# Performance work log

Hardware: AMD Instinct MI355X
Metric: run time of the kernel (lower is better)

## Reference

```python
"""Two layers of a hybrid diffusion / flow-matching backbone over latent tokens.

Each layer has one adaLN-modulated mixing sub-layer made of three parallel head groups:
  A) short gated convolution (width 3), B) windowed GQA with sink logit and 2-D axial rotary,
  C) Conformer convolution module.
All three read the same normalised input through ONE combined input projection and write
through ONE output projection. A squared-ReLU MLP follows.
Context tokens form an un-noised prefix that uses the same weights, is modulated by c_ctx,
and only reads context tokens. Latent queries attend to their window plus all context keys.

Inputs:  x (BATCH, SEQ, D_MODEL), c (BATCH, D_MODEL), ctx (BATCH, CTX_LEN, D_MODEL), c_ctx (D_MODEL,)
         plus per-layer parameters stacked on a leading DEPTH axis.
Output:  latent stream (BATCH, SEQ, D_MODEL).
"""
import jax, jax.numpy as jnp
from jax import lax

D_MODEL = 1024
BATCH = 2
SEQ = 16384
DEPTH = 2

GRID_W = 64
CTX_LEN = 256
HEAD_DIM = 64
N_HEADS = 8
N_KV_HEADS = 2
D_ATTN = N_HEADS * HEAD_DIM
D_CONV_A = 256
D_CONF = 256
D_MIX = D_CONV_A + D_ATTN + D_CONF
SHORT_CONV_W = 3
CONF_CONV_W = 31
WINDOW = 128
BLOCK = 128
D_FF = 4 * D_MODEL
ROPE_BASE = 10000.0
EPS = 1e-6
NEG_INF = -1e30

OFF_Q = 3 * D_CONV_A
OFF_K = OFF_Q + D_ATTN
OFF_V = OFF_K + N_KV_HEADS * HEAD_DIM
OFF_C = OFF_V + N_KV_HEADS * HEAD_DIM
D_IN = OFF_C + 2 * D_CONF


def rms_norm(x, g):
    x32 = x.astype(jnp.float32)
    y = x32 * lax.rsqrt(jnp.mean(x32 * x32, axis=-1, keepdims=True) + EPS)
    return y.astype(x.dtype) * g


def layer_norm(x, g, b):
    x32 = x.astype(jnp.float32)
    mu = jnp.mean(x32, axis=-1, keepdims=True)
    xc = x32 - mu
    y = xc * lax.rsqrt(jnp.mean(xc * xc, axis=-1, keepdims=True) + EPS)
    return y.astype(x.dtype) * g + b


def modulate(h, shift, scale):
    return h * (1 + scale) + shift


def heads(t, n):
    return t.reshape(t.shape[:-1] + (n, HEAD_DIM))


def depthwise_conv(x, w, b=None):
    """Centred depthwise convolution over positions. x (B, L, C), w (K, C)."""
    k = w.shape[0]
    y = lax.conv_general_dilated(
        x, w[:, None, :], window_strides=(1,), padding=[(k // 2, k // 2)],
        dimension_numbers=('NWC', 'WIO', 'NWC'), feature_group_count=x.shape[-1])
    return y if b is None else y + b


def axial_rope(t, row, col):
    """2-D axial rotary: first half of head dims rotated by row, second half by column.
    t (B, S, H, HEAD_DIM); row, col (S,)."""
    d_axis = HEAD_DIM // 2
    half = d_axis // 2
    inv_freq = ROPE_BASE ** (-jnp.arange(0, d_axis, 2, dtype=jnp.float32) / d_axis)

    def rot(u, pos):
        ang = pos.astype(jnp.float32)[:, None] * inv_freq[None, :]
        cos = jnp.cos(ang)[None, :, None, :].astype(u.dtype)
        sin = jnp.sin(ang)[None, :, None, :].astype(u.dtype)
        u1, u2 = u[..., :half], u[..., half:]
        return jnp.concatenate([u1 * cos - u2 * sin, u1 * sin + u2 * cos], axis=-1)

    return jnp.concatenate([rot(t[..., :d_axis], row), rot(t[..., d_axis:], col)], axis=-1)


def window_attention(q, k, v, kc, vc, sink):
    """Latent queries: one softmax over windowed latent keys + all context keys + sink.
    q (B, S, H, dh); k, v (B, S, KVH, dh); kc, vc (B, CTX, KVH, dh); sink (H,)."""
    B, S, H, dh = q.shape
    KVH = k.shape[2]
    G = H // KVH
    nb = S // BLOCK
    n_ctx = kc.shape[1]
    scale = dh ** -0.5
    qb = q.reshape(B, nb, BLOCK, KVH, G, dh)

    def band(t):
        tp = jnp.pad(t, ((0, 0), (BLOCK, BLOCK), (0, 0), (0, 0))).reshape(B, nb + 2, BLOCK, KVH, dh)
        return jnp.concatenate([tp[:, :-2], tp[:, 1:-1], tp[:, 2:]], axis=2)

    kw, vw = band(k), band(v)
    s_loc = jnp.einsum('bnqkgd,bnskd->bnkgqs', qb, kw).astype(jnp.float32) * scale
    qi = jnp.arange(BLOCK)
    si = jnp.arange(3 * BLOCK)
    rel = si[None, :] - BLOCK - qi[:, None]
    kpos = jnp.arange(nb)[:, None] * BLOCK - BLOCK + si[None, :]
    valid = (jnp.abs(rel) <= WINDOW)[None] & ((kpos >= 0) & (kpos < S))[:, None, :]
    s_loc = jnp.where(valid[None, :, None, None], s_loc, NEG_INF)
    s_ctx = jnp.einsum('bnqkgd,bckd->bnkgqc', qb, kc).astype(jnp.float32) * scale
    sink_col = jnp.broadcast_to(sink.astype(jnp.float32).reshape(1, 1, KVH, G, 1, 1),
                                s_loc.shape[:-1] + (1,))
    p = jax.nn.softmax(jnp.concatenate([s_loc, s_ctx, sink_col], axis=-1), axis=-1).astype(v.dtype)
    n_loc = 3 * BLOCK
    o = (jnp.einsum('bnkgqs,bnskd->bnqkgd', p[..., :n_loc], vw)
         + jnp.einsum('bnkgqc,bckd->bnqkgd', p[..., n_loc:n_loc + n_ctx], vc))
    return o.reshape(B, S, H * dh)


def context_attention(q, k, v, sink):
    """Context queries attend to all context keys + sink. q (B, C, H, dh); k, v (B, C, KVH, dh)."""
    B, C, H, dh = q.shape
    KVH = k.shape[2]
    G = H // KVH
    qg = q.reshape(B, C, KVH, G, dh)
    s = jnp.einsum('bqkgd,bckd->bkgqc', qg, k).astype(jnp.float32) * (dh ** -0.5)
    sink_col = jnp.broadcast_to(sink.astype(jnp.float32).reshape(1, KVH, G, 1, 1), s.shape[:-1] + (1,))
    p = jax.nn.softmax(jnp.concatenate([s, sink_col], axis=-1), axis=-1).astype(v.dtype)
    o = jnp.einsum('bkgqc,bckd->bqkgd', p[..., :-1], v)
    return o.reshape(B, C, H * dh)


def short_conv_mix(u, w):
    """Short gated conv: B * conv3(C * x_in); u (..., 3*D_CONV_A)."""
    x_in, b_gate, c_gate = jnp.split(u, 3, axis=-1)
    return b_gate * depthwise_conv(c_gate * x_in, w)


def conformer_conv(u, w, b, g, beta):
    """Conformer conv module: GLU -> depthwise conv (31) -> LayerNorm over channels -> swish."""
    val, gate = jnp.split(u, 2, axis=-1)
    y = depthwise_conv(val * jax.nn.sigmoid(gate), w, b)
    return jax.nn.silu(layer_norm(y, g, beta))


def sq_relu_mlp(h, w1, w2):
    return jnp.square(jax.nn.relu(h @ w1)) @ w2


def setup_inputs(seed: int = 0) -> dict:
    key = jax.random.key(seed)
    ks = jax.random.split(key, 24)
    L = DEPTH

    def nrm(k, shape, s):
        return jax.random.normal(k, shape, jnp.float32) * s

    return {
        "x": nrm(ks[0], (BATCH, SEQ, D_MODEL), 1.0),
        "c": nrm(ks[1], (BATCH, D_MODEL), 1.0),
        "ctx": nrm(ks[2], (BATCH, CTX_LEN, D_MODEL), 1.0),
        "c_ctx": nrm(ks[3], (D_MODEL,), 1.0),
        "w_mod": nrm(ks[4], (L, D_MODEL, 6 * D_MODEL), 0.5 * D_MODEL ** -0.5),
        "b_mod": nrm(ks[5], (L, 6 * D_MODEL), 0.02),
        "norm1_g": 1.0 + nrm(ks[6], (L, D_MODEL), 0.05),
        "w_in": nrm(ks[7], (L, D_MODEL, D_IN), D_MODEL ** -0.5),
        "conv_a_w": nrm(ks[8], (L, SHORT_CONV_W, D_CONV_A), SHORT_CONV_W ** -0.5),
        "q_norm_g": 1.0 + nrm(ks[9], (L, HEAD_DIM), 0.05),
        "k_norm_g": 1.0 + nrm(ks[10], (L, HEAD_DIM), 0.05),
        "attn_sink": nrm(ks[11], (L, N_HEADS), 0.5),
        "conv_c_w": nrm(ks[12], (L, CONF_CONV_W, D_CONF), CONF_CONV_W ** -0.5),
        "conv_c_b": nrm(ks[13], (L, D_CONF), 0.02),
        "ln_c_g": 1.0 + nrm(ks[14], (L, D_CONF), 0.05),
        "ln_c_b": nrm(ks[15], (L, D_CONF), 0.02),
        "w_out": nrm(ks[16], (L, D_MIX, D_MODEL), D_MIX ** -0.5),
        "norm2_g": 1.0 + nrm(ks[17], (L, D_MODEL), 0.05),
        "w_mlp1": nrm(ks[18], (L, D_MODEL, D_FF), D_MODEL ** -0.5),
        "w_mlp2": nrm(ks[19], (L, D_FF, D_MODEL), D_FF ** -0.5),
    }


def reference(x, c, ctx, c_ctx, w_mod, b_mod, norm1_g, w_in, conv_a_w, q_norm_g, k_norm_g,
              attn_sink, conv_c_w, conv_c_b, ln_c_g, ln_c_b, w_out, norm2_g, w_mlp1, w_mlp2):
    S = x.shape[1]
    ROWS = S // GRID_W
    row = jnp.repeat(jnp.arange(ROWS, dtype=jnp.int32), GRID_W)
    col = jnp.tile(jnp.arange(GRID_W, dtype=jnp.int32), ROWS)
    xc = ctx
    silu_c = jax.nn.silu(c)
    silu_cc = jax.nn.silu(c_ctx)

    for i in range(DEPTH):
        last = i == DEPTH - 1
        mod_l = (silu_c @ w_mod[i] + b_mod[i])[:, None, :]
        sh1, sc1, g1, sh2, sc2, g2 = jnp.split(mod_l, 6, axis=-1)
        mod_c = silu_cc @ w_mod[i] + b_mod[i]
        csh1, csc1, cg1, csh2, csc2, cg2 = jnp.split(mod_c, 6, axis=-1)

        hc = modulate(rms_norm(xc, norm1_g[i]), csh1, csc1)
        if last:
            uc_kv = hc @ w_in[i][:, OFF_K:OFF_C]
            kc_raw, vc_raw = uc_kv[..., :OFF_V - OFF_K], uc_kv[..., OFF_V - OFF_K:]
        else:
            uc = hc @ w_in[i]
            kc_raw, vc_raw = uc[..., OFF_K:OFF_V], uc[..., OFF_V:OFF_C]
        kc = rms_norm(heads(kc_raw, N_KV_HEADS), k_norm_g[i])
        vc = heads(vc_raw, N_KV_HEADS)

        h = modulate(rms_norm(x, norm1_g[i]), sh1, sc1)
        u = h @ w_in[i]
        q = axial_rope(rms_norm(heads(u[..., OFF_Q:OFF_K], N_HEADS), q_norm_g[i]), row, col)
        k = axial_rope(rms_norm(heads(u[..., OFF_K:OFF_V], N_KV_HEADS), k_norm_g[i]), row, col)
        v = heads(u[..., OFF_V:OFF_C], N_KV_HEADS)
        y = jnp.concatenate([
            short_conv_mix(u[..., :OFF_Q], conv_a_w[i]),
            window_attention(q, k, v, kc, vc, attn_sink[i]),
            conformer_conv(u[..., OFF_C:], conv_c_w[i], conv_c_b[i], ln_c_g[i], ln_c_b[i]),
        ], axis=-1)
        x = x + g1 * (y @ w_out[i])
        x = x + g2 * sq_relu_mlp(modulate(rms_norm(x, norm2_g[i]), sh2, sc2), w_mlp1[i], w_mlp2[i])

        if not last:
            qc = rms_norm(heads(uc[..., OFF_Q:OFF_K], N_HEADS), q_norm_g[i])
            yc = jnp.concatenate([
                short_conv_mix(uc[..., :OFF_Q], conv_a_w[i]),
                context_attention(qc, kc, vc, attn_sink[i]),
                conformer_conv(uc[..., OFF_C:], conv_c_w[i], conv_c_b[i], ln_c_g[i], ln_c_b[i]),
            ], axis=-1)
            xc = xc + cg1 * (yc @ w_out[i])
            xc = xc + cg2 * sq_relu_mlp(modulate(rms_norm(xc, norm2_g[i]), csh2, csc2),
                                        w_mlp1[i], w_mlp2[i])
    return x
```

## Files before the change

### kernel.hip

```cpp
#include <hip/hip_runtime.h>
#include <cstdio>
#include <cstdint>

template <int K> __device__ __forceinline__ float xlane_f(float v) {
    return __builtin_bit_cast(float, __builtin_amdgcn_ds_swizzle(__builtin_bit_cast(int, v), (K << 10) | 0x1F));
}
__device__ __forceinline__ float xadd32(float v) { const unsigned b = __float_as_uint(v); auto r = __builtin_amdgcn_permlane32_swap(b, b, false, false); const unsigned r0 = r[0], r1 = r[1]; return __uint_as_float(r0) + __uint_as_float(r1); }
__device__ __forceinline__ float xmax32(float v) { const unsigned b = __float_as_uint(v); auto r = __builtin_amdgcn_permlane32_swap(b, b, false, false); const unsigned r0 = r[0], r1 = r[1]; return fmaxf(__uint_as_float(r0), __uint_as_float(r1)); }
__device__ __forceinline__ float xget32(float v, bool upper) { const unsigned b = __float_as_uint(v); auto r = __builtin_amdgcn_permlane32_swap(b, b, false, false); const unsigned r0 = r[0], r1 = r[1]; return __uint_as_float(upper ? r0 : r1); }
template <int K> __device__ __forceinline__ float xadd(float v) { if constexpr (K == 32) return xadd32(v); else return v + xlane_f<K>(v); }
template <int K> __device__ __forceinline__ float xmaxk(float v) { if constexpr (K == 32) return xmax32(v); else return fmaxf(v, xlane_f<K>(v)); }

#ifndef REP_MIX
#define REP_MIX 1
#endif
#ifndef REP_ATT
#define REP_ATT 1
#endif
#ifndef REP_CONV
#define REP_CONV 1
#endif
#ifndef REP_P01
#define REP_P01 1
#endif
#ifndef REP_G0
#define REP_G0 1
#endif
#ifndef REP_G4
#define REP_G4 1
#endif
#ifndef REP_G2
#define REP_G2 1
#endif
#ifndef REP_G5
#define REP_G5 1
#endif
#ifndef REP_QK
#define REP_QK 1
#endif
#ifndef MK_PER_PHASE
#define MK_PER_PHASE 0
#endif

namespace pg8 {
#define PG8_LAS __attribute__((address_space(3)))
typedef unsigned short bf16_t;
typedef short bf16x8 __attribute__((ext_vector_type(8)));
typedef float f32x4 __attribute__((ext_vector_type(4)));
typedef unsigned u32x4 __attribute__((ext_vector_type(4)));
constexpr int BM = 256, BK = 64, HALF = 128, HTB = HALF * BK * 2, STAGE_BYTES = 8 * HTB, NXCD = 8, WGM = 8;

__host__ __device__ __forceinline__ int lds_byte(int r, int c) { return r * 128 + ((((c >> 3) ^ (r & 7)) << 4) | ((c & 7) * 2)); }
__host__ __device__ __forceinline__ void stage_rc(int b, int& R, int& C) { R = b >> 7; C = ((((b >> 4) & 7) ^ (R & 7)) << 3); }
__host__ __device__ __forceinline__ int perm32(int rho) { const int n = rho >> 4, i = rho & 15; return 8 * (i >> 2) + 4 * n + (i & 3); }

struct Unit { int pm, pn; };
struct Gemm { const bf16_t* A; const bf16_t* Bt; int M, N, K; size_t bvar; int lda = 0; size_t apanel = 0; };
__host__ __device__ __forceinline__ int variant_of(int pm) { return pm < 64 ? 0 : (pm < 128 ? 1 : 2); }

struct StaticOrder {
    int nM, nN, nwg, G, c;
    __host__ __device__ void init(int M, int N, int G_, int c_) { nM = M / BM; nN = N / BM; nwg = nM * nN; G = G_; c = c_; }
    __host__ __device__ bool next(int i, Unit& u) const {
        const long L = (long)i * G + c; if (L >= nwg) return false;
        int wgid = (int)L; { const int q = nwg / NXCD, r = nwg % NXCD, xcd = wgid % NXCD, off = wgid / NXCD; wgid = (xcd < r ? xcd * (q + 1) : r * (q + 1) + (xcd - r) * q) + off; }
        const int nig = WGM * nN, gid = wgid / nig, fm = gid * WGM, gsz = (nM - fm) < WGM ? (nM - fm) : WGM;
        u.pm = fm + ((wgid % nig) % gsz); u.pn = (wgid % nig) / gsz; return true;
    }
    __device__ __forceinline__ void a_ready(const Unit&) const {}
    __device__ __forceinline__ void done(const Unit&) const {}
};

__device__ __forceinline__ unsigned cvt_pk_bf16(float lo, float hi) { unsigned r; asm volatile("v_cvt_pk_bf16_f32 %0, %1, %2" : "=v"(r) : "v"(lo), "v"(hi)); return r; }

#define PG8_EPI_BAR() do { asm volatile("s_waitcnt lgkmcnt(0)" ::: "memory"); __builtin_amdgcn_s_barrier(); asm volatile("" ::: "memory"); } while (0)

struct EpiTabs { PG8_LAS int* US; PG8_LAS float* RS; PG8_LAS float* BT; PG8_LAS float* S1; PG8_LAS float* B1; };
template <class Sched> __device__ __forceinline__ void epi_tables(const Sched& S, const float* stat, const float* bias, int bias_vstride, int N, float eps, const EpiTabs& T) {
    int tid_ = threadIdx.x; asm volatile("" : "+v"(tid_)); const int tid = tid_;
    Unit u; S.next(0, u);
    const int v0 = variant_of(u.pm);
    int pm0 = -1, pm1 = -1, pm2 = -1, pm3 = -1, nslot = 0;
#pragma unroll 1
    for (int i = 0; i < 64; ++i) {
        if (!S.next(i, u)) break;
        int sl = 255;
        if (variant_of(u.pm) == v0) {
            if (u.pm == pm0) sl = 0; else if (u.pm == pm1) sl = 1; else if (u.pm == pm2) sl = 2; else if (u.pm == pm3) sl = 3;
            else if (nslot < 4) { sl = nslot; if (nslot == 0) pm0 = u.pm; else if (nslot == 1) pm1 = u.pm; else if (nslot == 2) pm2 = u.pm; else pm3 = u.pm; ++nslot; }
        }
        if (tid == 0) T.US[i] = sl;
    }
#pragma unroll 1
    for (int k = 0; k < nslot; ++k) { const int pm = k == 0 ? pm0 : (k == 1 ? pm1 : (k == 2 ? pm2 : pm3));
        if (tid < 256) { const f32x4 p = *(const f32x4*)(stat + (size_t)(pm * BM + tid) * 4); T.RS[k * 256 + tid] = 1.0f / sqrtf(((p[0] + p[1]) + (p[2] + p[3])) * (1.0f / 1024.0f) + eps); } }
    for (int idx = tid; idx < N / 4; idx += 512) *(PG8_LAS f32x4*)(T.BT + 4 * idx) = *(const f32x4*)(bias + (size_t)v0 * bias_vstride + 4 * idx);
    PG8_EPI_BAR();
}
__device__ __forceinline__ void epi_lookup(const EpiTabs& T, int ui, const Unit& u, const float* stat, const float* bias, int bias_vstride, float eps, const PG8_LAS float*& rsp, const PG8_LAS float*& btp) {
    const int slot = __builtin_amdgcn_readfirstlane(T.US[ui < 64 ? ui : 63]);
    if (ui < 64 && slot != 255) { rsp = T.RS + slot * 256; btp = T.BT + u.pn * BM; }
    else {
        int tid = threadIdx.x; asm volatile("" : "+v"(tid));
        if (tid < 256) { const f32x4 p = *(const f32x4*)(stat + (size_t)(u.pm * BM + tid) * 4); T.S1[tid] = 1.0f / sqrtf(((p[0] + p[1]) + (p[2] + p[3])) * (1.0f / 1024.0f) + eps); }
        else if (tid < 320) *(PG8_LAS f32x4*)(T.B1 + 4 * (tid - 256)) = *(const f32x4*)(bias + (size_t)variant_of(u.pm) * bias_vstride + u.pn * BM + 4 * (tid - 256));
        PG8_EPI_BAR();
        rsp = T.S1; btp = T.B1;
    }
}

template <int ACT> struct EpiNormAct {
    static constexpr bool PERM = true, AFTER_DRAIN = false;
    bf16_t* O; int ldc; const float* stat; const float* bias; int bias_vstride; int N; EpiTabs T; float eps; size_t opanel = 0;
    template <class Sched> __device__ __forceinline__ void prepare(const Sched& S) const { epi_tables(S, stat, bias, bias_vstride, N, eps, T); }
    __device__ __forceinline__ void operator()(const f32x4 (&acc)[2][2][4][2], const Unit& u, int wr, int wc, int fr, int fq, int ui) const {
        const PG8_LAS float* rsp; const PG8_LAS float* btp; epi_lookup(T, ui, u, stat, bias, bias_vstride, eps, rsp, btp);
        const int col0 = u.pn * BM + wc * 64 + 8 * fq;
        int bo = wc * 64 + 8 * fq, ro = wr * 64 + fr; asm volatile("" : "+v"(bo), "+v"(ro));
        f32x4 bv[2][2];
#pragma unroll
        for (int bj = 0; bj < 2; ++bj)
#pragma unroll
            for (int n = 0; n < 2; ++n) bv[bj][n] = *(const PG8_LAS f32x4*)(btp + bo + bj * 32 + 4 * n);
#pragma unroll
        for (int ai = 0; ai < 2; ++ai)
#pragma unroll
            for (int m = 0; m < 4; ++m) { const int rl = ai * HALF + wr * 64 + m * 16 + fr; const float rs = rsp[ro + ai * HALF + m * 16];
                bf16_t* rowp = O + (size_t)(u.pm * BM + rl) * ldc + (opanel ? (size_t)(col0 / ldc) * opanel + (col0 % ldc) : (size_t)col0);
#pragma unroll
                for (int bj = 0; bj < 2; ++bj) { f32x4 v0 = acc[ai][bj][m][0] * rs + bv[bj][0], v1 = acc[ai][bj][m][1] * rs + bv[bj][1];
                    if (ACT == 1) {
#pragma unroll
                        for (int e = 0; e < 4; ++e) { const float a = fmaxf(v0[e], 0.f), b = fmaxf(v1[e], 0.f); v0[e] = a * a; v1[e] = b * b; } }
                    u32x4 w; w.x = cvt_pk_bf16(v0[0], v0[1]); w.y = cvt_pk_bf16(v0[2], v0[3]); w.z = cvt_pk_bf16(v1[0], v1[1]); w.w = cvt_pk_bf16(v1[2], v1[3]);
                    *(u32x4*)(rowp + bj * 32) = w; } }
    }
};

struct EpiIn {
    static constexpr bool PERM = true, AFTER_DRAIN = false;
    bf16_t* U; const float* stat; const float* bias; const float* qg; const float* kg; const float* rope; EpiTabs T; PG8_LAS float* RT; float eps, qscale;
    template <class Sched> __device__ __forceinline__ void prepare(const Sched& S) const {
        int tid_ = threadIdx.x; asm volatile("" : "+v"(tid_));
        *(PG8_LAS f32x4*)(T.BT + 2048 + 4 * tid_) = *(const f32x4*)(rope + 4 * tid_);
        Unit u;
#pragma unroll 1
        for (int i = 0; i < 16; ++i) { if (!S.next(i, u)) break;
            if (tid_ < 128) RT[i * 128 + tid_] = rope[(size_t)((((u.pm * BM) & 16383) >> 6) + (tid_ >> 5)) * 32 + (tid_ & 31)]; }
        epi_tables(S, stat, bias, 2048, 2048, eps, T); }
    __device__ __forceinline__ void operator()(const f32x4 (&acc)[2][2][4][2], const Unit& u, int wr, int wc, int fr, int fq, int ui) const {
        const PG8_LAS float* S; const PG8_LAS float* btp; epi_lookup(T, ui, u, stat, bias, 2048, eps, S, btp);
        const int col0 = u.pn * BM + wc * 64 + 8 * fq;
        int bo = wc * 64 + 8 * fq, ro = wr * 64 + fr; asm volatile("" : "+v"(bo), "+v"(ro)); const PG8_LAS float* const Sr = S + ro;
        f32x4 bv[2][2];
#pragma unroll
        for (int bj = 0; bj < 2; ++bj)
#pragma unroll
            for (int n = 0; n < 2; ++n) bv[bj][n] = *(const PG8_LAS f32x4*)(btp + bo + bj * 32 + 4 * n);
        const bool head = (u.pn == 3 || u.pn == 4 || (u.pn == 5 && wc < 2));
        if (!head) {
#pragma unroll
            for (int ai = 0; ai < 2; ++ai)
#pragma unroll
                for (int m = 0; m < 4; ++m) { const int rl = ai * HALF + wr * 64 + m * 16 + fr; const float rs = Sr[ai * HALF + m * 16];
                    bf16_t* rowp = U + (size_t)(u.pm * BM + rl) * 2048 + col0;
#pragma unroll
                    for (int bj = 0; bj < 2; ++bj) { const f32x4 v0 = acc[ai][bj][m][0] * rs + bv[bj][0], v1 = acc[ai][bj][m][1] * rs + bv[bj][1];
                        u32x4 w; w.x = cvt_pk_bf16(v0[0], v0[1]); w.y = cvt_pk_bf16(v0[2], v0[3]); w.z = cvt_pk_bf16(v1[0], v1[1]); w.w = cvt_pk_bf16(v1[2], v1[3]);
                        *(u32x4*)(rowp + bj * 32) = w; } }
            return;
        }
        const bool isk = (u.pn == 5);
        const float* gsrc = (isk ? kg : qg) + 8 * fq; const float gmul = isk ? 1.0f : qscale;
        float gl[2][8];
#pragma unroll
        for (int bj = 0; bj < 2; ++bj)
#pragma unroll
            for (int j = 0; j < 8; ++j) gl[bj][j] = gsrc[32 * bj + j] * gmul;
        const bool upper = (fq & 2) != 0;
        int cto = 2048 + fr * 32 + 16 * (fq & 1), rto = (ui < 16 ? ui : 0) * 128 + wr * 32 + 16 * (fq & 1); asm volatile("" : "+v"(cto), "+v"(rto));
        const PG8_LAS float* const ctb = T.BT + cto; const PG8_LAS float* const rtb = RT + rto;
#pragma unroll
        for (int ai = 0; ai < 2; ++ai) {
            f32x4 q0, q1, q2, q3;
            if (ui < 16) { const PG8_LAS f32x4* rp = (const PG8_LAS f32x4*)(rtb + ai * 64); q0 = rp[0]; q1 = rp[1]; q2 = rp[2]; q3 = rp[3]; }
            else { const f32x4* rp = (const f32x4*)(rope + (size_t)((((u.pm * BM + ai * HALF + wr * 64) & 16383) >> 6) * 16 + 8 * (fq & 1)) * 2); q0 = rp[0]; q1 = rp[1]; q2 = rp[2]; q3 = rp[3]; }
            const float csr[8] = {q0[0], q0[2], q1[0], q1[2], q2[0], q2[2], q3[0], q3[2]}, snr[8] = {q0[1], q0[3], q1[1], q1[3], q2[1], q2[3], q3[1], q3[3]};
#pragma unroll
            for (int m = 0; m < 4; ++m) { const int rl = ai * HALF + wr * 64 + m * 16 + fr; const float rs = Sr[ai * HALF + m * 16]; const int row = u.pm * BM + rl;
                const PG8_LAS f32x4* cp = (const PG8_LAS f32x4*)(ctb + m * 16 * 32);
                const f32x4 c0 = cp[0], c1 = cp[1], c2 = cp[2], c3 = cp[3];
                const float csc[8] = {c0[0], c0[2], c1[0], c1[2], c2[0], c2[2], c3[0], c3[2]}, snc[8] = {c0[1], c0[3], c1[1], c1[3], c2[1], c2[3], c3[1], c3[3]};
                float ss = 0.f;
#pragma unroll
                for (int bj = 0; bj < 2; ++bj) { const f32x4 v0 = acc[ai][bj][m][0] * rs + bv[bj][0], v1 = acc[ai][bj][m][1] * rs + bv[bj][1];
                    ss += (v0[0] * v0[0] + v0[1] * v0[1]) + (v0[2] * v0[2] + v0[3] * v0[3]) + (v1[0] * v1[0] + v1[1] * v1[1]) + (v1[2] * v1[2] + v1[3] * v1[3]); }
                ss = xadd<16>(ss); ss = xadd<32>(ss);
                const float rn = __builtin_amdgcn_rsqf(ss * (1.0f / 64.0f) + eps);
                bf16_t* rowp = U + (size_t)row * 2048 + col0;
#pragma unroll
                for (int bj = 0; bj < 2; ++bj) { const f32x4 v0 = acc[ai][bj][m][0] * rs + bv[bj][0], v1 = acc[ai][bj][m][1] * rs + bv[bj][1];
                    float x[8] = {v0[0], v0[1], v0[2], v0[3], v1[0], v1[1], v1[2], v1[3]};
#pragma unroll
                    for (int j = 0; j < 8; ++j) { const float xv = x[j] * rn * gl[bj][j]; const float pv = xget32(xv, upper);
                        const float cs = bj ? csc[j] : csr[j], sn = bj ? snc[j] : snr[j];
                        x[j] = upper ? (pv * sn + xv * cs) : (xv * cs - pv * sn); }
                    u32x4 w; w.x = cvt_pk_bf16(x[0], x[1]); w.y = cvt_pk_bf16(x[2], x[3]); w.z = cvt_pk_bf16(x[4], x[5]); w.w = cvt_pk_bf16(x[6], x[7]);
                    *(u32x4*)(rowp + bj * 32) = w; } }
        }
    }
};

template <bool FINAL> struct EpiRes {
    static constexpr bool PERM = true, AFTER_DRAIN = false;
    const bf16_t* xb; bf16_t* xbo; float* out; const float* gate; int gate_vstride; float* stat_out; PG8_LAS float* P;
    template <class Sched> __device__ __forceinline__ void prepare(const Sched&) const {}
    __device__ __forceinline__ void operator()(const f32x4 (&acc)[2][2][4][2], const Unit& u, int wr, int wc, int fr, int fq, int) const {
        int tid_ = threadIdx.x; asm volatile("" : "+v"(tid_)); const int tid = tid_;
        const bf16_t* xbp = xb + (size_t)u.pm * BM * 1024; bf16_t* xop = xbo + (size_t)u.pm * BM * 1024;
        float* op = out + (size_t)u.pm * BM * 1024;
        const int col0 = u.pn * BM + wc * 64 + 8 * fq;
        int lo_ = (wr * 64 + fr) * 1024 + wc * 64 + 8 * fq; asm volatile("" : "+v"(lo_));
        const unsigned lo = (unsigned)lo_ + (unsigned)(u.pn * BM);
        const float* gp = gate + (size_t)variant_of(u.pm) * gate_vstride + col0;
        f32x4 gv[2][2];
#pragma unroll
        for (int bj = 0; bj < 2; ++bj)
#pragma unroll
            for (int n = 0; n < 2; ++n) gv[bj][n] = *(const f32x4*)(gp + bj * 32 + 4 * n);
#pragma unroll
        for (int ai = 0; ai < 2; ++ai) {
            u32x4 xr[4][2];
#pragma unroll
            for (int m = 0; m < 4; ++m)
#pragma unroll
                for (int bj = 0; bj < 2; ++bj) xr[m][bj] = *(const u32x4*)(xbp + (lo + (unsigned)((ai * HALF + m * 16) * 1024 + bj * 32)));
#pragma unroll
            for (int m = 0; m < 4; ++m) { const int rl = ai * HALF + wr * 64 + m * 16 + fr; const unsigned off = lo + (unsigned)((ai * HALF + m * 16) * 1024); float ss = 0.f;
#pragma unroll
                for (int bj = 0; bj < 2; ++bj) {
                    const u32x4 xi = xr[m][bj];
                    const f32x4 a0 = (f32x4){__uint_as_float(xi.x << 16), __uint_as_float(xi.x & 0xffff0000u), __uint_as_float(xi.y << 16), __uint_as_float(xi.y & 0xffff0000u)};
                    const f32x4 a1 = (f32x4){__uint_as_float(xi.z << 16), __uint_as_float(xi.z & 0xffff0000u), __uint_as_float(xi.w << 16), __uint_as_float(xi.w & 0xffff0000u)};
                    const f32x4 o0 = a0 + gv[bj][0] * acc[ai][bj][m][0], o1 = a1 + gv[bj][1] * acc[ai][bj][m][1];
                    if (FINAL) { *(f32x4*)(op + off + bj * 32) = o0; *(f32x4*)(op + off + bj * 32 + 4) = o1; }
                    else {
                        u32x4 w; w.x = cvt_pk_bf16(o0[0], o0[1]); w.y = cvt_pk_bf16(o0[2], o0[3]); w.z = cvt_pk_bf16(o1[0], o1[1]); w.w = cvt_pk_bf16(o1[2], o1[3]);
                        *(u32x4*)(xop + off + bj * 32) = w;
                        ss += (o0[0] * o0[0] + o0[1] * o0[1]) + (o0[2] * o0[2] + o0[3] * o0[3]) + (o1[0] * o1[0] + o1[1] * o1[1]) + (o1[2] * o1[2] + o1[3] * o1[3]); } }
                if (!FINAL) { ss = xadd<16>(ss); ss = xadd<32>(ss); if (fq == 0) P[rl * 4 + wc] = ss; } }
        }
        if (!FINAL) {
            PG8_EPI_BAR();
            if (tid < 256) { const f32x4 p = *(const PG8_LAS f32x4*)(P + tid * 4); stat_out[(size_t)(u.pm * BM + tid) * 4 + u.pn] = (p[0] + p[1]) + (p[2] + p[3]); }
        }
    }
};

template <class Epi, class Sched, bool ALIGN_EPI = false, bool SP2 = false>
__device__ __forceinline__ void gemm_phase(PG8_LAS unsigned char* lds, const Gemm g, const Sched& S, const Epi& E) {
    int tid_ = threadIdx.x; asm volatile("" : "+v"(tid_));
    const int tid = tid_, wid = __builtin_amdgcn_readfirstlane(tid >> 6), lane = tid & 63, wr = wid >> 2, wc = wid & 3, fr = lane & 15, fq = lane >> 4;
    const int K = g.K, nt = K / BK, lda = g.lda ? g.lda : g.K, ktpp = g.apanel ? lda / BK : nt; const size_t apan = g.apanel;
    unsigned voffA[2], voffB[2];
#pragma unroll
    for (int i = 0; i < 2; ++i) { int R, C; stage_rc(tid * 16 + i * 8192, R, C); const int Rb = Epi::PERM ? (64 * (R >> 5) + perm32(R & 31)) : R;
        voffA[i] = (unsigned)(R * lda + C) * 2u; voffB[i] = (unsigned)(Rb * K + C) * 2u; }
    const size_t kstep = (size_t)(BK * 2);
    const size_t hstepB = (size_t)(Epi::PERM ? 32 : HALF) * K * 2, hstepA = (size_t)HALF * lda * 2;
    const size_t tstep = (size_t)BM * K * 2, tstepA = 2 * hstepA;
    const unsigned ldsw = (unsigned)wid * 1024u;
    const int aoff = lds_byte(wr * 64 + fr, fq * 8), boff = lds_byte(wc * 32 + fr, fq * 8);
    const int aoff1 = aoff ^ 64, boff1 = boff ^ 64;
#define PG8_SA(b, h) (((b) * 2 + (h)) * HTB)
#define PG8_SB(b, h) ((4 + (b) * 2 + (h)) * HTB)
#define PG8_STAGE(bufoff, gbase, voff) do { _Pragma("unroll") for (int _i = 0; _i < 2; ++_i) \
        __builtin_amdgcn_global_load_lds((const unsigned*)((const char*)(gbase) + (voff)[_i]), (PG8_LAS unsigned*)(lds + (bufoff) + ldsw + _i * 8192), 16, 0, 0); } while (0)
#define PG8_LDA(dst, b, h) do { _Pragma("unroll") for (int m = 0; m < 4; ++m) _Pragma("unroll") for (int k = 0; k < 2; ++k) dst[m][k] = *(const PG8_LAS bf16x8*)(lds + PG8_SA(b, h) + (k ? aoff1 : aoff) + m * 2048); } while (0)
#define PG8_LDB(dst, b, h) do { _Pragma("unroll") for (int n = 0; n < 2; ++n) _Pragma("unroll") for (int k = 0; k < 2; ++k) dst[n][k] = *(const PG8_LAS bf16x8*)(lds + PG8_SB(b, h) + (k ? boff1 : boff) + n * 2048); } while (0)
#define PG8_MMA(ai, bj, At, Bt) do { __builtin_amdgcn_s_setprio(1); _Pragma("unroll") for (int m = 0; m < 4; ++m) _Pragma("unroll") for (int n = 0; n < 2; ++n) _Pragma("unroll") for (int k = 0; k < 2; ++k) \
        acc[ai][bj][m][n] = __builtin_amdgcn_mfma_f32_16x16x32_bf16(Bt[n][k], At[m][k], acc[ai][bj][m][n], 0, 0, 0); __builtin_amdgcn_s_setprio(0); } while (0)
#define PG8_WAIT_V(n) asm volatile("s_waitcnt vmcnt(" #n ")" ::: "memory")
#define PG8_WAIT_L(n) asm volatile("s_waitcnt lgkmcnt(" #n ")" ::: "memory")
#define PG8_BAR __builtin_amdgcn_s_barrier()
#define PG8_SCHED __builtin_amdgcn_sched_barrier(0)
    Unit cur, nxt; int ui = 0;
    if (!S.next(0, cur)) return;
    E.prepare(S);
    f32x4 acc[2][2][4][2];
#pragma unroll
    for (int a = 0; a < 2; ++a)
#pragma unroll
        for (int b = 0; b < 2; ++b)
#pragma unroll
            for (int m = 0; m < 4; ++m)
#pragma unroll
                for (int n = 0; n < 2; ++n) acc[a][b][m][n] = (f32x4){0.f, 0.f, 0.f, 0.f};
    bf16x8 At[4][2], B0[2][2], B1[2][2];
    const char* cA = (const char*)g.A + (size_t)cur.pm * tstepA; const char* cB = (const char*)g.Bt + (size_t)variant_of(cur.pm) * g.bvar + (size_t)cur.pn * tstep;
    S.a_ready(cur);
    if constexpr (SP2) {
        PG8_STAGE(PG8_SB(0, 0), cB, voffB); PG8_STAGE(PG8_SB(0, 1), cB + hstepB, voffB); PG8_STAGE(PG8_SA(0, 0), cA, voffA); PG8_STAGE(PG8_SA(0, 1), cA + hstepA, voffA);
        if (wr == 1) PG8_BAR;
        PG8_WAIT_V(2); PG8_BAR;
        PG8_STAGE(PG8_SB(1, 0), cB + kstep, voffB); PG8_STAGE(PG8_SA(1, 0), cA + kstep, voffA); PG8_STAGE(PG8_SB(1, 1), cB + hstepB + kstep, voffB);
        PG8_WAIT_V(6); PG8_BAR;
    } else {
        PG8_STAGE(PG8_SB(0, 0), cB, voffB); PG8_STAGE(PG8_SA(0, 0), cA, voffA); PG8_STAGE(PG8_SB(0, 1), cB + hstepB, voffB); PG8_STAGE(PG8_SA(0, 1), cA + hstepA, voffA);
        if (wr == 1) PG8_BAR;
        PG8_WAIT_V(4); PG8_BAR;
        PG8_STAGE(PG8_SB(1, 0), cB + kstep, voffB); PG8_STAGE(PG8_SA(1, 0), cA + kstep, voffA); PG8_STAGE(PG8_SB(1, 1), cB + hstepB + kstep, voffB);
        PG8_WAIT_V(6); PG8_BAR;
    }
    for (;;) {
        const bool has_next = S.next(ui + 1, nxt);
        const char* nA = has_next ? (const char*)g.A + (size_t)nxt.pm * tstepA : cA;
        const char* nB = has_next ? (const char*)g.Bt + (size_t)variant_of(nxt.pm) * g.bvar + (size_t)nxt.pn * tstep : cB;
        for (int t = 0; t < nt; t += 2) {
            const bool last = (t == nt - 2);
            const int t2 = t + 2; const size_t ak0 = (size_t)(t / ktpp) * apan + (size_t)(t % ktpp) * kstep, ak2 = (size_t)(t2 / ktpp) * apan + (size_t)(t2 % ktpp) * kstep;
            const char* a1 = cA + ak0 + kstep;
            const char* a2 = last ? nA : cA + ak2; const char* b2 = last ? nB : cB + (size_t)(t + 2) * kstep;
            const char* a3 = a2 + kstep; const char* b3 = b2 + kstep;
            if (last && has_next) S.a_ready(nxt);
            if constexpr (SP2) {
            PG8_LDB(B0, 0, 0); PG8_LDB(B1, 0, 1); PG8_SCHED; PG8_LDA(At, 0, 0); PG8_STAGE(PG8_SA(1, 1), a1 + hstepA, voffA);
            PG8_WAIT_V(8); PG8_WAIT_L(0); PG8_BAR; PG8_MMA(0, 0, At, B0); PG8_MMA(0, 1, At, B1); PG8_BAR; PG8_SCHED;
            PG8_LDA(At, 0, 1); PG8_STAGE(PG8_SB(0, 0), b2, voffB); PG8_STAGE(PG8_SB(0, 1), b2 + hstepB, voffB); PG8_STAGE(PG8_SA(0, 0), a2, voffA);
            PG8_WAIT_V(8); PG8_WAIT_L(0); PG8_BAR; PG8_MMA(1, 0, At, B0); PG8_MMA(1, 1, At, B1); PG8_BAR; PG8_SCHED;
            PG8_LDB(B0, 1, 0); PG8_LDB(B1, 1, 1); PG8_SCHED; PG8_LDA(At, 1, 0); PG8_STAGE(PG8_SA(0, 1), a2 + hstepA, voffA);
            PG8_WAIT_V(8); PG8_WAIT_L(0); PG8_BAR; PG8_MMA(0, 0, At, B0); PG8_MMA(0, 1, At, B1); PG8_BAR; PG8_SCHED;
            PG8_LDA(At, 1, 1); PG8_STAGE(PG8_SB(1, 0), b3, voffB); PG8_STAGE(PG8_SB(1, 1), b3 + hstepB, voffB); PG8_STAGE(PG8_SA(1, 0), a3, voffA);
            PG8_WAIT_V(8); PG8_WAIT_L(0); PG8_BAR; PG8_MMA(1, 0, At, B0); PG8_MMA(1, 1, At, B1); PG8_BAR; PG8_SCHED;
            } else {
            PG8_LDB(B0, 0, 0); PG8_SCHED; PG8_LDA(At, 0, 0); PG8_STAGE(PG8_SA(1, 1), a1 + hstepA, voffA);
            PG8_WAIT_L(8); PG8_BAR; PG8_WAIT_L(0); PG8_MMA(0, 0, At, B0); PG8_BAR; PG8_SCHED;
            PG8_LDB(B1, 0, 1); PG8_STAGE(PG8_SB(0, 0), b2, voffB);
            PG8_BAR; PG8_WAIT_L(0); PG8_MMA(0, 1, At, B1); PG8_BAR;
            PG8_LDA(At, 0, 1); PG8_STAGE(PG8_SA(0, 0), a2, voffA);
            PG8_BAR; PG8_WAIT_L(0); PG8_MMA(1, 0, At, B0); PG8_BAR; PG8_SCHED;
            PG8_STAGE(PG8_SB(0, 1), b2 + hstepB, voffB);
            PG8_WAIT_V(6); PG8_BAR; PG8_MMA(1, 1, At, B1); PG8_BAR;
            PG8_LDB(B0, 1, 0); PG8_SCHED; PG8_LDA(At, 1, 0); PG8_STAGE(PG8_SA(0, 1), a2 + hstepA, voffA);
            PG8_WAIT_L(8); PG8_BAR; PG8_WAIT_L(0); PG8_MMA(0, 0, At, B0); PG8_BAR; PG8_SCHED;
            PG8_LDB(B1, 1, 1); PG8_STAGE(PG8_SB(1, 0), b3, voffB);
            PG8_BAR; PG8_WAIT_L(0); PG8_MMA(0, 1, At, B1); PG8_BAR;
            PG8_LDA(At, 1, 1); PG8_STAGE(PG8_SA(1, 0), a3, voffA);
            PG8_BAR; PG8_WAIT_L(0); PG8_MMA(1, 0, At, B0); PG8_BAR; PG8_SCHED;
            PG8_STAGE(PG8_SB(1, 1), b3 + hstepB, voffB);
            PG8_WAIT_V(6); PG8_BAR; PG8_MMA(1, 1, At, B1); PG8_BAR;
            }
        }
        if constexpr (ALIGN_EPI) { if (wr == 0) PG8_BAR; }
        if constexpr (!Epi::AFTER_DRAIN) { E(acc, cur, wr, wc, fr, fq, ui); S.done(cur); }
        if (!has_next) break;
#pragma unroll
        for (int a = 0; a < 2; ++a)
#pragma unroll
            for (int b = 0; b < 2; ++b)
#pragma unroll
                for (int m = 0; m < 4; ++m)
#pragma unroll
                    for (int n = 0; n < 2; ++n) acc[a][b][m][n] = (f32x4){0.f, 0.f, 0.f, 0.f};
        cur = nxt; cA = nA; cB = nB; ++ui;
        if constexpr (ALIGN_EPI) { if (wr == 1) PG8_BAR; }
    }
    PG8_WAIT_V(0);
    if constexpr (!ALIGN_EPI) { if (wr == 0) PG8_BAR; }
    PG8_BAR;
#undef PG8_SA
#undef PG8_SB
#undef PG8_STAGE
#undef PG8_LDA
#undef PG8_LDB
#undef PG8_MMA
#undef PG8_WAIT_V
#undef PG8_WAIT_L
#undef PG8_BAR
#undef PG8_SCHED
}
}

constexpr int NWAVES = 8;
constexpr int DM = 1024, DIN = 2048, DFF = 4096, SEQ = 16384, NBATCH = 2, CTXL = 256, NLAYER = 2;
constexpr int MLAT = NBATCH * SEQ, MCTX = NBATCH * CTXL, MTOT = MLAT + MCTX;
constexpr int OFF_Q = 768, OFF_K = 1280, OFF_V = 1408, OFF_C = 1536;
constexpr int NHEAD = 8, NKV = 2, HD = 64;
constexpr float EPS = 1e-6f;
constexpr int MODW = 6 * DM;
constexpr int KSPLIT = 8;
constexpr float QSCALE = 0.125f * 1.4426950408889634f;

constexpr size_t MiB = 1u << 20;
constexpr size_t WS_CTL = 0, CTL_ZERO_BYTES = 36864;
constexpr size_t WS_MODP = 1 * MiB;
constexpr size_t WS_MOD = 3 * MiB;
constexpr size_t WS_BIAS1 = 3 * MiB + 256 * 1024;
constexpr size_t WS_BIAS2 = 3 * MiB + 512 * 1024;
constexpr size_t WS_ROPE = 3 * MiB + 768 * 1024;
constexpr size_t WS_STAT1 = 4 * MiB;
constexpr size_t WS_STAT2 = 5 * MiB;
constexpr size_t WS_STATC1 = 5 * MiB + 640 * 1024;
constexpr size_t WS_STATC2 = 5 * MiB + 704 * 1024;
constexpr size_t WS_XC = 6 * MiB;
constexpr size_t WS_WIN = 8 * MiB;
constexpr size_t WS_WOUT = 32 * MiB;
constexpr size_t WS_W1 = 36 * MiB;
constexpr size_t WS_W2 = 84 * MiB;
constexpr size_t WS_XB = 100 * MiB;
constexpr size_t WS_U = 165 * MiB;
constexpr size_t WS_Y = 425 * MiB;
constexpr size_t WS_H = 165 * MiB;
constexpr size_t WS_END = 491 * MiB;
constexpr size_t WS_SCRATCH = 491 * MiB;
static_assert(WS_H + (size_t)MTOT * DFF * 2 <= WS_Y && WS_Y + (size_t)MTOT * DM * 2 <= WS_END && WS_U + (size_t)MTOT * DIN * 2 <= WS_Y && WS_XB + (size_t)MTOT * DM * 2 <= WS_U, "ws map");
constexpr int CW_BAR = 4096;
static_assert((CW_BAR + 4224) * 4 <= (int)CTL_ZERO_BYTES, "barrier words inside the per-call memset");

constexpr int RING_OFF = 0, RING_BYTES = 131072;
constexpr int LDSCTL_OFF = RING_BYTES, MISC_OFF = LDSCTL_OFF + 320;
constexpr int EPI_US_OFF = RING_BYTES + 512;
constexpr int EPI_S_OFF = RING_BYTES + 1024;
constexpr int EPI_P_OFF = RING_BYTES + 2048;
constexpr int EPI_RS_OFF = RING_BYTES + 10240;
constexpr int EPI_BT_OFF = RING_BYTES + 14336;
constexpr int EPI_B1_OFF = RING_BYTES + 30720;
constexpr int EPI_RT_OFF = RING_BYTES + 31744;
constexpr int LDS_BYTES = RING_BYTES + 32256;
static_assert(EPI_P_OFF + 8192 <= EPI_RS_OFF && LDS_BYTES <= 163840, "LDS map");

#define GAS __attribute__((address_space(1)))
#define LAS __attribute__((address_space(3)))
typedef unsigned short bf16;
typedef unsigned v4u __attribute__((ext_vector_type(4)));
typedef unsigned v2u __attribute__((ext_vector_type(2)));
typedef float f32x4 __attribute__((ext_vector_type(4)));
typedef GAS unsigned gu32;
#define RLX_AGENT __ATOMIC_RELAXED, __HIP_MEMORY_SCOPE_AGENT
#define LDS_WAIT() asm volatile("s_waitcnt lgkmcnt(0)" ::: "memory")
typedef float f32x2_t __attribute__((ext_vector_type(2)));
typedef __bf16 bf16x2_t __attribute__((ext_vector_type(2)));
__device__ __forceinline__ unsigned pk2(float lo, float hi) { f32x2_t v = {lo, hi}; bf16x2_t b = __builtin_convertvector(v, bf16x2_t); return __builtin_bit_cast(unsigned, b); }
__device__ __forceinline__ unsigned f2bf(float f) { return pk2(f, 0.f) & 0xffffu; }
__device__ __forceinline__ float bflo(unsigned w) { return __builtin_bit_cast(float, w << 16); }
__device__ __forceinline__ float bfhi(unsigned w) { return __builtin_bit_cast(float, w & 0xffff0000u); }
__device__ __forceinline__ float bf1(bf16 h) { return __builtin_bit_cast(float, (unsigned)h << 16); }
__device__ __forceinline__ float sigmoidf_(float v) { return __builtin_amdgcn_rcpf(1.0f + __expf(-v)); }

#define XB_TMO      128
#define XB_XCNT(j)  (256  + 64 * (j))
#define XB_XSUB(j)  (1280 + 64 * (j))
#define XB_XGEN(j)  (2304 + 64 * (j))
#define XB_TOP      3328
#define XB_TOPGEN   3392
#define XB_LSUB(j)  (3456 + 16 * (j))
#define XB_LGEN(j)  (3712 + 16 * (j))
#define XB_XCCOF(i) (3968 + (i))
#define XCD_BAR_WORDS 4224
#define XB_SPIN_CAP (1u << 18)
__device__ __forceinline__ unsigned xb_ld(unsigned* p)              { return __hip_atomic_load(p, __ATOMIC_RELAXED, __HIP_MEMORY_SCOPE_AGENT); }
__device__ __forceinline__ unsigned xb_add(unsigned* p, unsigned v) { return __hip_atomic_fetch_add(p, v, __ATOMIC_RELAXED, __HIP_MEMORY_SCOPE_AGENT); }
__device__ __forceinline__ unsigned xb_xcc_id() { return (unsigned)__builtin_amdgcn_s_getreg((3 << 11) | 20) & 0xFu; }
#define XB_SPIN(cond, bar) do { unsigned _sp = 0; while (cond) { __builtin_amdgcn_s_sleep(1); \
    if ((++_sp & 255u) == 0u) { if (xb_ld(&(bar)[XB_TMO])) break; if (_sp > XB_SPIN_CAP) { atomicAdd(&(bar)[XB_TMO], 1u); break; } } } } while (0)
struct XcdBarrier { unsigned* bar; unsigned x; volatile LAS unsigned* st; };
__device__ __forceinline__ XcdBarrier xcd_barrier_post(unsigned* bar, volatile LAS unsigned* st) {
    XcdBarrier b; b.bar = bar; b.x = xb_xcc_id(); b.st = st;
    if (threadIdx.x == 0) (void)xb_add(&bar[XB_XCNT(b.x)], 1u);
    return b;
}
__device__ __forceinline__ void xcd_barrier_complete(unsigned* bar, unsigned x, unsigned& nloc, unsigned& nx) {
    const unsigned G = gridDim.x * gridDim.y * gridDim.z;
    unsigned sum, cnt, mine, sp = 0u;
    for (;;) {
        sum = 0u; cnt = 0u; mine = 0u;
#pragma unroll
        for (unsigned j = 0; j < 16; ++j) { const unsigned c = xb_ld(&bar[XB_XCNT(j)]); sum += c; cnt += (c > 0u) ? 1u : 0u; mine = (j == x) ? c : mine; }
        if (sum == G) break;
        __builtin_amdgcn_s_sleep(1);
        if ((++sp & 255u) == 0u) { if (xb_ld(&bar[XB_TMO])) break; if (sp > XB_SPIN_CAP) { atomicAdd(&bar[XB_TMO], 1u); break; } }
    }
    nloc = mine > 0u ? mine : 1u; nx = cnt > 0u ? cnt : 1u;
}
__device__ __forceinline__ void xcd_barrier(const XcdBarrier& b) {
    asm volatile("s_waitcnt vmcnt(0)" ::: "memory");
    __syncthreads();
    if (threadIdx.x == 0) {
        unsigned* bar = b.bar;
        __builtin_amdgcn_s_waitcnt(0);
        unsigned nloc = b.st[0], nx = b.st[1];
        if (nloc == 0u) { xcd_barrier_complete(bar, b.x, nloc, nx); b.st[0] = nloc; b.st[1] = nx; }
        const unsigned old = xb_add(&bar[XB_XSUB(b.x)], 1u);
        const unsigned gen = old / nloc;
        if (old + 1u == (gen + 1u) * nloc) {
            __builtin_amdgcn_fence(__ATOMIC_RELEASE, "agent");
            asm volatile("s_waitcnt vmcnt(0)" ::: "memory");
            const unsigned og = xb_add(&bar[XB_TOP], 1u);
            const unsigned tg = og / nx;
            if (og + 1u == (tg + 1u) * nx) xb_add(&bar[XB_TOPGEN], 1u);
            else XB_SPIN(xb_ld(&bar[XB_TOPGEN]) == tg, bar);
            __builtin_amdgcn_fence(__ATOMIC_ACQUIRE, "agent");
            xb_add(&bar[XB_XGEN(b.x)], 1u);
            asm volatile("s_waitcnt vmcnt(0)" ::: "memory");
        } else {
            XB_SPIN(xb_ld(&bar[XB_XGEN(b.x)]) == gen, bar);
            __builtin_amdgcn_fence(__ATOMIC_ACQUIRE, "agent");
            asm volatile("s_waitcnt vmcnt(0)" ::: "memory");
        }
    }
    __syncthreads();
}

__device__ __forceinline__ void xcc_local_barrier(const XcdBarrier& b) {
    asm volatile("s_waitcnt vmcnt(0)" ::: "memory");
    __syncthreads();
    if (threadIdx.x == 0) {
        unsigned* bar = b.bar;
        __builtin_amdgcn_s_waitcnt(0);
        const unsigned nloc = b.st[0];
        const unsigned old = xb_add(&bar[XB_LSUB(b.x)], 1u);
        const unsigned gen = old / nloc;
        if (old + 1u == (gen + 1u) * nloc) { xb_add(&bar[XB_LGEN(b.x)], 1u); }
        else { XB_SPIN(xb_ld(&bar[XB_LGEN(b.x)]) == gen, bar); }
        __builtin_amdgcn_fence(__ATOMIC_ACQUIRE, "agent");
        asm volatile("s_waitcnt vmcnt(0)" ::: "memory");
    }
    __syncthreads();
}

struct Args {
    const float* in[20]; float* out; unsigned char* ws; int ph_lo, ph_hi;
};
struct Frame {
    LAS unsigned char* lds;
    int tid, lane, wave, vcu, G;
    const float *x, *c, *ctx, *c_ctx, *w_mod, *b_mod, *norm1_g, *w_in, *conv_a_w, *q_norm_g, *k_norm_g, *attn_sink, *conv_c_w, *conv_c_b, *ln_c_g, *ln_c_b, *w_out, *norm2_g, *w_mlp1, *w_mlp2;
    float* out;
    float *modp, *mod, *bias1, *bias2, *rope, *stat1, *stat2, *statc1, *statc2, *xc;
    bf16 *win_t, *wout_t, *w1_t, *w2_t, *xb, *u, *y, *h;
};

__device__ __forceinline__ float wave_sum(float v) { v = xadd<1>(v); v = xadd<2>(v); v = xadd<4>(v); v = xadd<8>(v); v = xadd<16>(v); return xadd<32>(v); }

__device__ __forceinline__ void sincos_d(double x, double& s, double& c) {
    const double TWO_PI = 6.283185307179586476925286766559;
    const double k = rint(x / TWO_PI); const double r = x - k * TWO_PI, r2 = r * r;
    double ts = r, tc = 1.0; s = r; c = 1.0;
#pragma unroll 1
    for (int i = 1; i <= 18; ++i) { tc *= -r2 / (double)((2 * i - 1) * (2 * i)); c += tc; ts *= -r2 / (double)((2 * i) * (2 * i + 1)); s += ts; }
}
__device__ __forceinline__ void p0_phase(Frame& F) {
    LAS float* sl = (LAS float*)(F.lds + RING_OFF);
    for (int item = blockIdx.x; item < NLAYER * KSPLIT * 12; item += F.G) {
        const int l = item / (KSPLIT * 12), rr = item % (KSPLIT * 12), ks = rr / 12, cc = rr % 12, n = cc * 512 + F.tid;
        __syncthreads();
        if (F.tid < 384) { const int r = F.tid >> 7, kk = F.tid & 127; const float cv = (r < 2) ? F.c[r * DM + ks * 128 + kk] : F.c_ctx[ks * 128 + kk]; sl[F.tid] = cv / (1.0f + expf(-cv)); }
        __syncthreads();
        const float* W = F.w_mod + (size_t)l * DM * MODW + (size_t)(ks * 128) * MODW + n;
        float a0 = 0.f, a1 = 0.f, a2 = 0.f;
#pragma unroll 8
        for (int kk = 0; kk < 128; ++kk) { const float w = W[(size_t)kk * MODW]; a0 += sl[kk] * w; a1 += sl[128 + kk] * w; a2 += sl[256 + kk] * w; }
        float* o = F.modp + ((size_t)(ks * NLAYER + l) * 3) * MODW + n;
        o[0] = a0; o[MODW] = a1; o[2 * MODW] = a2;
    }
    __syncthreads();
    const int gw = F.vcu * NWAVES + F.wave, NGW = F.G * NWAVES;
    for (int row = gw; row < MTOT; row += NGW) {
        const float* src = (row < MLAT) ? F.x + (size_t)row * DM : F.ctx + (size_t)(row - MLAT) * DM;
        const f32x4* xr = (const f32x4*)src + F.lane;
        f32x4 v[4]; float q[4];
#pragma unroll
        for (int j = 0; j < 4; ++j) { v[j] = xr[64 * j]; q[j] = wave_sum((v[j].x * v[j].x + v[j].y * v[j].y) + (v[j].z * v[j].z + v[j].w * v[j].w)); }
        unsigned long long* o8 = (unsigned long long*)(F.xb + (size_t)row * DM) + F.lane;
#pragma unroll
        for (int j = 0; j < 4; ++j) o8[64 * j] = (unsigned long long)pk2(v[j].x, v[j].y) | ((unsigned long long)pk2(v[j].z, v[j].w) << 32);
        if (F.lane == 0) *(f32x4*)(F.stat1 + (size_t)row * 4) = (f32x4){q[0], q[1], q[2], q[3]};
        if (row >= MLAT) {
#pragma unroll
            for (int j = 0; j < 4; ++j) { float p = (v[j].x * v[j].x + v[j].y * v[j].y) + (v[j].z * v[j].z + v[j].w * v[j].w);
                p = xadd<1>(p); p = xadd<2>(p); p = xadd<4>(p); p = xadd<8>(p);
                if ((F.lane & 15) == 0) F.statc1[(size_t)(row - MLAT) * 16 + 4 * j + (F.lane >> 4)] = p; }
        }
    }
    if (blockIdx.x == F.G - 1) {
        const float inv_freq[16] = {1.0f, 0.5623413324356079f, 0.3162277638912201f, 0.17782793939113617f, 0.10000000149011612f, 0.05623413249850273f, 0.03162277489900589f, 0.017782794311642647f,
                                    0.009999999776482582f, 0.005623413249850273f, 0.003162277629598975f, 0.0017782794311642647f, 0.0010000000474974513f, 0.000562341301701963f, 0.0003162277571391314f, 0.00017782794020604342f};
        for (int idx = F.tid; idx < 256 * 16; idx += NWAVES * 64) {
            const int pos = idx >> 4, i = idx & 15;
            float fr = 1.0f;
#pragma unroll
            for (int j = 0; j < 16; ++j) fr = (i == j) ? inv_freq[j] : fr;
            const float ang = (float)pos * fr; double s, c; sincos_d((double)ang, s, c);
            F.rope[idx * 2] = (float)c; F.rope[idx * 2 + 1] = (float)s;
        }
    }
}

__device__ __forceinline__ void p1_transpose_item(Frame& F, const float* W, int K, int N, bf16* WT, size_t vstride, int nvar, const float* gvec, int layer, int scoff, LAS float* scr, int item) {
    const int lane = F.lane;
    const int nblk = N / 32, kb = item / nblk, nb = item % nblk, k0 = 64 * kb, n0 = 32 * nb;
    LAS float* gsl = scr + 64 * 33;
#pragma unroll 8
    for (int i = 0; i < 32; ++i) { const int kk = 2 * i + (lane >> 5); scr[kk * 33 + (lane & 31)] = W[(size_t)(k0 + kk) * N + n0 + (lane & 31)]; }
    if (gvec) {
        const float g = gvec[k0 + lane];
#pragma unroll
        for (int v = 0; v < 3; ++v) { float s = F.b_mod[layer * MODW + scoff + k0 + lane];
#pragma unroll
            for (int p = 0; p < KSPLIT; ++p) s += F.modp[((size_t)(p * NLAYER + layer) * 3 + v) * MODW + scoff + k0 + lane];
            gsl[v * 64 + lane] = g * (1.0f + s); }
    }
    LDS_WAIT(); asm volatile("" ::: "memory");
    const int c = lane & 7;
    for (int v = 0; v < nvar; ++v) {
        float sc[8];
#pragma unroll
        for (int e = 0; e < 8; ++e) sc[e] = gvec ? gsl[v * 64 + 8 * c + e] : 1.0f;
#pragma unroll
        for (int j = 0; j < 4; ++j) { const int n = (lane >> 3) + 8 * j; const LAS float* s = scr + (8 * c) * 33 + n;
            v4u o; o.x = pk2(s[0 * 33] * sc[0], s[1 * 33] * sc[1]); o.y = pk2(s[2 * 33] * sc[2], s[3 * 33] * sc[3]); o.z = pk2(s[4 * 33] * sc[4], s[5 * 33] * sc[5]); o.w = pk2(s[6 * 33] * sc[6], s[7 * 33] * sc[7]);
            *(v4u*)(WT + (size_t)v * vstride + (size_t)(n0 + n) * K + k0 + 8 * c) = o; }
    }
    LDS_WAIT(); asm volatile("" ::: "memory");
}
__device__ __forceinline__ void p1_phase(Frame& F) {
    {
        LAS float* shl = (LAS float*)(F.lds + RING_OFF);
        LAS float* red = shl + 3 * 1024;
        for (int item = blockIdx.x; item < NLAYER * 96; item += F.G) {
            const int l = item / 96, j = item % 96; const bool is_in = j < 32;
            const int N = is_in ? DIN : DFF, c0 = (is_in ? j : j - 32) * 64, shoff = is_in ? 0 : 3 * DM;
            const float* W = (is_in ? F.w_in + (size_t)l * DM * DIN : F.w_mlp1 + (size_t)l * DM * DFF);
            __syncthreads();
            for (int idx = F.tid; idx < 3 * 1024; idx += NWAVES * 64) { const int v = idx >> 10, k = idx & 1023; float s = F.b_mod[l * MODW + shoff + k];
#pragma unroll
                for (int p = 0; p < KSPLIT; ++p) s += F.modp[((size_t)(p * NLAYER + l) * 3 + v) * MODW + shoff + k];
                shl[idx] = s; }
            __syncthreads();
            const int col = F.tid & 63, kg = F.tid >> 6;
            const float* Wp = W + (size_t)(kg * 128) * N + c0 + col;
            float a0 = 0.f, a1 = 0.f, a2 = 0.f;
#pragma unroll 8
            for (int kk = 0; kk < 128; ++kk) { const float w = Wp[(size_t)kk * N]; const int k = kg * 128 + kk; a0 += shl[k] * w; a1 += shl[1024 + k] * w; a2 += shl[2048 + k] * w; }
            red[(kg * 3 + 0) * 64 + col] = a0; red[(kg * 3 + 1) * 64 + col] = a1; red[(kg * 3 + 2) * 64 + col] = a2;
            __syncthreads();
            if (F.tid < 192) { const int v = F.tid >> 6, cc = F.tid & 63; float s = 0.f;
#pragma unroll
                for (int g = 0; g < 8; ++g) s += red[(g * 3 + v) * 64 + cc];
                float* dst = is_in ? F.bias1 + ((size_t)l * 3 + v) * DIN : F.bias2 + ((size_t)l * 3 + v) * DFF;
                dst[c0 + cc] = s; }
        }
        __syncthreads();
    }
    for (int idx = blockIdx.x * (NWAVES * 64) + F.tid; idx < NLAYER * 3 * MODW; idx += F.G * NWAVES * 64) {
        const int l = idx / (3 * MODW), rem = idx % (3 * MODW), v = rem / MODW, n = rem % MODW;
        float s = F.b_mod[l * MODW + n];
#pragma unroll
        for (int p = 0; p < KSPLIT; ++p) s += F.modp[((size_t)(p * NLAYER + l) * 3 + v) * MODW + n];
        F.mod[idx] = s;
    }
    LAS float* scr = (LAS float*)(F.lds + RING_OFF + F.wave * 16384);
    const int gw = F.vcu * NWAVES + F.wave, NGW = F.G * NWAVES;
    constexpr int I_IN = (DM / 64) * (DIN / 32), I_1 = (DM / 64) * (DFF / 32), I_O = (DM / 64) * (DM / 32), I_2 = (DFF / 64) * (DM / 32), I_L = I_IN + I_1 + I_O + I_2;
    for (int it = gw; it < NLAYER * I_L; it += NGW) {
        const int l = it / I_L; int r = it % I_L;
        if (r < I_IN) { p1_transpose_item(F, F.w_in + (size_t)l * DM * DIN, DM, DIN, F.win_t + (size_t)l * 3 * DIN * DM, (size_t)DIN * DM, 3, F.norm1_g + l * DM, l, 1 * DM, scr, r); continue; } r -= I_IN;
        if (r < I_1) { p1_transpose_item(F, F.w_mlp1 + (size_t)l * DM * DFF, DM, DFF, F.w1_t + (size_t)l * 3 * DFF * DM, (size_t)DFF * DM, 3, F.norm2_g + l * DM, l, 4 * DM, scr, r); continue; } r -= I_1;
        if (r < I_O) { p1_transpose_item(F, F.w_out + (size_t)l * DM * DM, DM, DM, F.wout_t + (size_t)l * DM * DM, 0, 1, nullptr, l, 0, scr, r); continue; } r -= I_O;
        p1_transpose_item(F, F.w_mlp2 + (size_t)l * DFF * DM, DFF, DM, F.w2_t + (size_t)l * DM * DFF, 0, 1, nullptr, l, 0, scr, r);
    }
}

typedef short cg_bf16x8 __attribute__((ext_vector_type(8)));
template <int MODE> __device__ __forceinline__ void ctx_gemm(Frame& F, const bf16* A, const bf16* Bt, int K, int ct0, int nct,
                                                            bf16* O, int ldo, const float* stat_in, const float* vecp  ,
                                                            const float* xi, float* xo, float* stat_out, const float* hnq = nullptr, const float* hnk = nullptr) {
    const int lane = F.lane, wave = F.wave, tid = F.tid, fr = lane & 15, fq = lane >> 4;
    LAS float* red = (LAS float*)(F.lds + RING_OFF);
    const int kslice = K / NWAVES;
    for (int it = blockIdx.x; it < 8 * nct; it += F.G) {
        const int rt = it & 7, ct = ct0 + (it >> 3), r0 = rt * 64, n0 = ct * 64;
        f32x4 acc[4][4];
#pragma unroll
        for (int mi = 0; mi < 4; ++mi)
#pragma unroll
            for (int ni = 0; ni < 4; ++ni) acc[mi][ni] = (f32x4){0.f, 0.f, 0.f, 0.f};
        const bf16* ap = A + (size_t)(r0 + fr) * K + wave * kslice + 8 * fq;
        const bf16* bp = Bt + (size_t)(n0 + fr) * K + wave * kslice + 8 * fq;
#pragma unroll 1
        for (int kc = 0; kc < kslice; kc += 128) {
            cg_bf16x8 af[4][4], bf[4][4];
#pragma unroll
            for (int kk = 0; kk < 4; ++kk)
#pragma unroll
                for (int i = 0; i < 4; ++i) { af[kk][i] = *(const cg_bf16x8*)(ap + (size_t)(16 * i) * K + kc + 32 * kk); bf[kk][i] = *(const cg_bf16x8*)(bp + (size_t)(16 * i) * K + kc + 32 * kk); }
#pragma unroll
            for (int kk = 0; kk < 4; ++kk)
#pragma unroll
                for (int mi = 0; mi < 4; ++mi)
#pragma unroll
                    for (int ni = 0; ni < 4; ++ni) acc[mi][ni] = __builtin_amdgcn_mfma_f32_16x16x32_bf16(bf[kk][ni], af[kk][mi], acc[mi][ni], 0, 0, 0);
        }
        __syncthreads();
#pragma unroll
        for (int mi = 0; mi < 4; ++mi)
#pragma unroll
            for (int ni = 0; ni < 4; ++ni) *(LAS f32x4*)(red + wave * 4096 + (16 * mi + fr) * 64 + 16 * ni + 4 * fq) = acc[mi][ni];
        __syncthreads();
        const int rl = tid >> 3, c8 = (tid & 7) * 8, row = r0 + rl, col = n0 + c8;
        f32x4 v0 = (f32x4){0.f, 0.f, 0.f, 0.f}, v1 = v0;
#pragma unroll
        for (int w = 0; w < NWAVES; ++w) { v0 += *(const LAS f32x4*)(red + w * 4096 + rl * 64 + c8); v1 += *(const LAS f32x4*)(red + w * 4096 + rl * 64 + c8 + 4); }
        if (MODE == 0 || MODE == 2) {
            float ss = 0.f;
#pragma unroll
            for (int j = 0; j < 4; ++j) { const f32x4 p = *(const f32x4*)(stat_in + (size_t)row * 16 + 4 * j); ss += (p[0] + p[1]) + (p[2] + p[3]); }
            const float rs = 1.0f / sqrtf(ss * (1.0f / 1024.0f) + EPS);
            const f32x4 b0 = *(const f32x4*)(vecp + col), b1 = *(const f32x4*)(vecp + col + 4);
            v0 = v0 * rs + b0; v1 = v1 * rs + b1;
            if (MODE == 0 && hnq != nullptr && ct >= OFF_Q / 64 && ct < OFF_V / 64) {
                float ss = (v0[0] * v0[0] + v0[1] * v0[1]) + (v0[2] * v0[2] + v0[3] * v0[3]) + (v1[0] * v1[0] + v1[1] * v1[1]) + (v1[2] * v1[2] + v1[3] * v1[3]);
                ss = xadd<1>(ss); ss = xadd<2>(ss); ss = xadd<4>(ss);
                const float rn = 1.0f / sqrtf(ss * (1.0f / 64.0f) + EPS);
                const bool isq = ct < OFF_K / 64; const float* gp = (isq ? hnq : hnk) + c8; const float gm = isq ? QSCALE * rn : rn;
                const f32x4 g0 = *(const f32x4*)gp, g1 = *(const f32x4*)(gp + 4);
                v0 = v0 * g0 * gm; v1 = v1 * g1 * gm;
            }
            if (MODE == 2) {
#pragma unroll
                for (int e = 0; e < 4; ++e) { const float a = fmaxf(v0[e], 0.f), b = fmaxf(v1[e], 0.f); v0[e] = a * a; v1[e] = b * b; } }
            v4u w; w.x = pk2(v0[0], v0[1]); w.y = pk2(v0[2], v0[3]); w.z = pk2(v1[0], v1[1]); w.w = pk2(v1[2], v1[3]);
            *(v4u*)(O + (size_t)(MLAT + row) * ldo + col) = w;
        } else {
            const f32x4 g0 = *(const f32x4*)(vecp + col), g1 = *(const f32x4*)(vecp + col + 4);
            const f32x4 a0 = *(const f32x4*)(xi + (size_t)row * DM + col), a1 = *(const f32x4*)(xi + (size_t)row * DM + col + 4);
            const f32x4 o0 = a0 + g0 * v0, o1 = a1 + g1 * v1;
            *(f32x4*)(xo + (size_t)row * DM + col) = o0; *(f32x4*)(xo + (size_t)row * DM + col + 4) = o1;
            v4u w; w.x = pk2(o0[0], o0[1]); w.y = pk2(o0[2], o0[3]); w.z = pk2(o1[0], o1[1]); w.w = pk2(o1[2], o1[3]);
            *(v4u*)(O + (size_t)(MLAT + row) * ldo + col) = w;
            float ss = (o0[0] * o0[0] + o0[1] * o0[1]) + (o0[2] * o0[2] + o0[3] * o0[3]) + (o1[0] * o1[0] + o1[1] * o1[1]) + (o1[2] * o1[2] + o1[3] * o1[3]);
            ss = xadd<1>(ss); ss = xadd<2>(ss); ss = xadd<4>(ss);
            if ((tid & 7) == 0) stat_out[(size_t)row * 16 + ct] = ss;
        }
    }
    __syncthreads();
}

constexpr int CV_OB = 65536 + 1024;
constexpr int CV_ST = CV_OB + 64 * 256 * 2;
static_assert(94 * 256 * 4 <= RING_BYTES && CV_ST + 512 <= RING_BYTES, "conv LDS map");
__device__ __forceinline__ void unpack8(const v4u w, float (&f)[8]) { f[0] = bflo(w.x); f[1] = bfhi(w.x); f[2] = bflo(w.y); f[3] = bfhi(w.y); f[4] = bflo(w.z); f[5] = bfhi(w.z); f[6] = bflo(w.w); f[7] = bfhi(w.w); }
__device__ __forceinline__ void conv_tile(Frame& F, int layer, int ti) {
    const int tid = F.tid, r0 = ti * 64;
    int s0, s1;
    if (r0 < MLAT) { s0 = r0 & ~(SEQ - 1); s1 = s0 + SEQ; } else { s0 = MLAT + ((r0 - MLAT) & ~(CTXL - 1)); s1 = s0 + CTXL; }
    LAS float* zl = (LAS float*)(F.lds + RING_OFF);
    LAS bf16* ob = (LAS bf16*)(F.lds + RING_OFF + CV_OB);
    LAS float* st = (LAS float*)(F.lds + RING_OFF + CV_ST);
    int cg_ = tid & 31; asm volatile("" : "+v"(cg_)); const int cg = cg_;
    const char* ub = (const char*)F.u;
    v4u zv[6], zg[6]; bool zok[6];
#pragma unroll
    for (int i = 0; i < 6; ++i) { const int rr = (tid >> 5) + 16 * i, row = r0 - 15 + rr; zok[i] = (rr < 94) && (row >= s0) && (row < s1);
        const unsigned off = (unsigned)(zok[i] ? row : r0) * (unsigned)(DIN * 2) + (unsigned)((OFF_C + 8 * cg) * 2); zv[i] = *(const v4u*)(ub + off); zg[i] = *(const v4u*)(ub + off + 512); }
    const int rb = r0 + 4 * (tid >> 5);
    v4u ax[6], ac[6]; bool aok[6];
#pragma unroll
    for (int k = 0; k < 6; ++k) { const int row = rb - 1 + k; aok[k] = (row >= s0) && (row < s1);
        const unsigned off = (unsigned)(aok[k] ? row : r0) * (unsigned)(DIN * 2) + (unsigned)(16 * cg); ax[k] = *(const v4u*)(ub + off); ac[k] = *(const v4u*)(ub + off + 1024); }
    __syncthreads();
#pragma unroll
    for (int i = 0; i < 6; ++i) { const int rr = (tid >> 5) + 16 * i; float a[8], g[8]; unpack8(zv[i], a); unpack8(zg[i], g);
        f32x4 z0, z1;
#pragma unroll
        for (int e = 0; e < 4; ++e) { z0[e] = zok[i] ? a[e] * sigmoidf_(g[e]) : 0.f; z1[e] = zok[i] ? a[4 + e] * sigmoidf_(g[4 + e]) : 0.f; }
        if (rr < 94) { *(LAS f32x4*)(zl + rr * 256 + 8 * cg) = z0; *(LAS f32x4*)(zl + rr * 256 + 8 * cg + 4) = z1; } }
    {
        v4u ab[4];
#pragma unroll
        for (int k = 0; k < 4; ++k) ab[k] = *(const v4u*)(ub + (unsigned)(rb + k) * (unsigned)(DIN * 2) + (unsigned)(512 + 16 * cg));
        const float* wa = F.conv_a_w + (size_t)layer * 3 * 256 + 8 * cg;
        float w0[8], w1[8], w2[8];
#pragma unroll
        for (int e = 0; e < 8; ++e) { w0[e] = wa[e]; w1[e] = wa[256 + e]; w2[e] = wa[512 + e]; }
        float pm[8], pc[8], pn[8];
        { float x[8], c[8]; unpack8(ax[0], x); unpack8(ac[0], c);
#pragma unroll
          for (int e = 0; e < 8; ++e) pm[e] = aok[0] ? x[e] * c[e] : 0.f;
          unpack8(ax[1], x); unpack8(ac[1], c);
#pragma unroll
          for (int e = 0; e < 8; ++e) pc[e] = aok[1] ? x[e] * c[e] : 0.f; }
#pragma unroll
        for (int k = 0; k < 4; ++k) { float x[8], c[8], b[8]; unpack8(ax[k + 2], x); unpack8(ac[k + 2], c); unpack8(ab[k], b);
#pragma unroll
            for (int e = 0; e < 8; ++e) pn[e] = aok[k + 2] ? x[e] * c[e] : 0.f;
            float y[8];
#pragma unroll
            for (int e = 0; e < 8; ++e) y[e] = b[e] * (w0[e] * pm[e] + w1[e] * pc[e] + w2[e] * pn[e]);
            v4u o; o.x = pk2(y[0], y[1]); o.y = pk2(y[2], y[3]); o.z = pk2(y[4], y[5]); o.w = pk2(y[6], y[7]);
            *(v4u*)(F.y + (size_t)(rb + k) * DM + 8 * cg) = o;
#pragma unroll
            for (int e = 0; e < 8; ++e) { pm[e] = pc[e]; pc[e] = pn[e]; } }
    }
    __syncthreads();
    int c_ = tid & 255; asm volatile("" : "+v"(c_));
    const int c = c_, half = tid >> 8;
    float acc[32];
    {
        float w[31];
#pragma unroll
        for (int j = 0; j < 31; ++j) w[j] = F.conv_c_w[(size_t)layer * 31 * 256 + j * 256 + c];
        const float bias = F.conv_c_b[layer * 256 + c];
#pragma unroll
        for (int i = 0; i < 32; ++i) acc[i] = bias;
#pragma unroll
        for (int r = 0; r < 62; ++r) { const float zv1 = zl[(half * 32 + r) * 256 + c];
#pragma unroll
            for (int i = 0; i < 32; ++i) { const int j = r - i; if (j >= 0 && j <= 30) acc[i] += w[j] * zv1; } }
    }
    __syncthreads();
#pragma unroll
    for (int i = 0; i < 32; ++i) zl[(half * 32 + i) * 256 + c] = acc[i];
    __syncthreads();
    {
        const int t = tid >> 3, part = tid & 7, lane = tid & 63; float sm = 0.f;
#pragma unroll 8
        for (int i = 0; i < 32; ++i) sm += zl[t * 256 + part * 32 + ((i + lane) & 31)];
        sm = xadd<1>(sm); sm = xadd<2>(sm); sm = xadd<4>(sm);
        const float mean = sm * (1.0f / 256.0f); float q = 0.f;
#pragma unroll 8
        for (int i = 0; i < 32; ++i) { const float d = zl[t * 256 + part * 32 + ((i + lane) & 31)] - mean; q += d * d; }
        q = xadd<1>(q); q = xadd<2>(q); q = xadd<4>(q);
        if (part == 0) { st[t * 2] = mean; st[t * 2 + 1] = 1.0f / sqrtf(q * (1.0f / 256.0f) + EPS); }
    }
    __syncthreads();
    {
        const float g = F.ln_c_g[layer * 256 + c], be = F.ln_c_b[layer * 256 + c];
#pragma unroll
        for (int i = 0; i < 32; ++i) { const int t = half * 32 + i; const float v = (acc[i] - st[t * 2]) * st[t * 2 + 1] * g + be;
            ob[t * 256 + c] = (bf16)f2bf(v * sigmoidf_(v)); }
    }
    __syncthreads();
#pragma unroll
    for (int i = 0; i < 4; ++i) { const int row = (tid >> 5) + 16 * i; const v4u v = *(const LAS v4u*)(ob + row * 256 + 8 * cg); *(v4u*)(F.y + (size_t)(r0 + row) * DM + 768 + 8 * cg) = v; }
}

typedef float f32x16 __attribute__((ext_vector_type(16)));
typedef short bf16x8_t __attribute__((ext_vector_type(8)));
typedef short s16x4_t __attribute__((ext_vector_type(4)));
constexpr int KSTR = 144, VSTR = 192;
constexpr int ATT_VA = 384 * KSTR, ATT_VB = 256 * KSTR;
constexpr int ATT_OST = 256 * KSTR + 256 * VSTR;
constexpr int ATT_LW = ATT_OST + 8 * 4096;
static_assert(ATT_VA + 384 * VSTR <= RING_BYTES && ATT_LW + 8 * 256 <= RING_BYTES, "attention LDS map");
__device__ __forceinline__ int crow(int r, int hi) { return (r & 3) + 8 * (r >> 2) + 4 * hi; }
__device__ __forceinline__ unsigned cvtpk_s(float lo, float hi) { f32x2_t v = {lo, hi}; bf16x2_t b = __builtin_convertvector(v, bf16x2_t); return __builtin_bit_cast(unsigned, b); }
__device__ __forceinline__ s16x4_t vtr(const LAS unsigned char* p) { return __builtin_bit_cast(s16x4_t, __builtin_amdgcn_ds_read_tr16_b64_v4i16((LAS s16x4_t*)p)); }

__device__ __forceinline__ void attn_stage(Frame& F, int row0, int nkeys, int kvh, int voff) {
    for (int idx = F.tid; idx < nkeys * 8; idx += NWAVES * 64) { const int key = idx >> 3, c = idx & 7;
        const bf16* src = F.u + (size_t)(row0 + key) * DIN + kvh * HD + 8 * c;
        const v4u kv = *(const v4u*)(src + OFF_K), vv = *(const v4u*)(src + OFF_V);
        *(LAS v4u*)(F.lds + key * KSTR + 16 * c) = kv; *(LAS v4u*)(F.lds + voff + key * VSTR + 16 * c) = vv; }
}
template <int MASK> __device__ __forceinline__ void attn_half_tile(bf16x8_t (&ka)[4], const LAS unsigned char* kpn_, const LAS unsigned char* vp_, const bf16x8_t (&qf)[2][4], f32x16 (&o)[2][2], float (&lsum)[2], float negshift, int hh, int kb, int qi0) {
    unsigned kpi = (unsigned)(size_t)kpn_, vpi = (unsigned)(size_t)vp_; asm volatile("" : "+v"(kpi), "+v"(vpi));
    const LAS unsigned char* kpn = (const LAS unsigned char*)(size_t)kpi; const LAS unsigned char* vp = (const LAS unsigned char*)(size_t)vpi;
    f32x16 p0, p1;
#pragma unroll
    for (int r = 0; r < 16; ++r) { p0[r] = negshift; p1[r] = negshift; }
#pragma unroll
    for (int ds = 0; ds < 4; ++ds) { p0 = __builtin_amdgcn_mfma_f32_32x32x16_bf16(ka[ds], qf[0][ds], p0, 0, 0, 0); p1 = __builtin_amdgcn_mfma_f32_32x32x16_bf16(ka[ds], qf[1][ds], p1, 0, 0, 0); }
    __builtin_amdgcn_sched_barrier(0);
#pragma unroll
    for (int ds = 0; ds < 4; ++ds) ka[ds] = *(const LAS bf16x8_t*)(kpn + ds * 32);
    s16x4_t vlo[2], vhi[2];
#pragma unroll
    for (int db = 0; db < 2; ++db) { vlo[db] = vtr(vp + db * 64); vhi[db] = vtr(vp + 8 * VSTR + db * 64); }
    __builtin_amdgcn_sched_barrier(0);
    float s0 = 0.f, s1 = 0.f;
#pragma unroll
    for (int r = 0; r < 16; ++r) {
        float e0 = __builtin_amdgcn_exp2f(p0[r]), e1 = __builtin_amdgcn_exp2f(p1[r]);
        if (MASK == 1) { const int kidx = kb + crow(r, hh); e0 = (kidx >= qi0) ? e0 : 0.f; e1 = (kidx >= qi0 + 32) ? e1 : 0.f; }
        if (MASK == 2) { const int kidx = kb + crow(r, hh); e0 = (kidx <= qi0) ? e0 : 0.f; e1 = (kidx <= qi0 + 32) ? e1 : 0.f; }
        p0[r] = e0; p1[r] = e1; s0 += e0; s1 += e1; }
    lsum[0] += s0; lsum[1] += s1;
#pragma unroll
    for (int ks = 0; ks < 2; ++ks) {
        v4u w0, w1;
        w0.x = cvtpk_s(p0[8 * ks + 0], p0[8 * ks + 1]); w0.y = cvtpk_s(p0[8 * ks + 2], p0[8 * ks + 3]); w0.z = cvtpk_s(p0[8 * ks + 4], p0[8 * ks + 5]); w0.w = cvtpk_s(p0[8 * ks + 6], p0[8 * ks + 7]);
        w1.x = cvtpk_s(p1[8 * ks + 0], p1[8 * ks + 1]); w1.y = cvtpk_s(p1[8 * ks + 2], p1[8 * ks + 3]); w1.z = cvtpk_s(p1[8 * ks + 4], p1[8 * ks + 5]); w1.w = cvtpk_s(p1[8 * ks + 6], p1[8 * ks + 7]);
        const bf16x8_t pa0 = __builtin_bit_cast(bf16x8_t, w0), pa1 = __builtin_bit_cast(bf16x8_t, w1);
        bf16x8_t vf[2];
#pragma unroll
        for (int db = 0; db < 2; ++db) vf[db] = (bf16x8_t){vlo[db][0], vlo[db][1], vlo[db][2], vlo[db][3], vhi[db][0], vhi[db][1], vhi[db][2], vhi[db][3]};
        if (ks == 0) {
#pragma unroll
            for (int db = 0; db < 2; ++db) { vlo[db] = vtr(vp + 16 * VSTR + db * 64); vhi[db] = vtr(vp + 24 * VSTR + db * 64); }
            __builtin_amdgcn_sched_barrier(0);
        }
#pragma unroll
        for (int db = 0; db < 2; ++db) {
            o[0][db] = __builtin_amdgcn_mfma_f32_32x32x16_bf16(pa0, vf[db], o[0][db], 0, 0, 0);
            o[1][db] = __builtin_amdgcn_mfma_f32_32x32x16_bf16(pa1, vf[db], o[1][db], 0, 0, 0); }
    }
}
__device__ __forceinline__ void attn_unit(Frame& F, int layer, int item) {
    const int lane = F.lane, wave = F.wave, r32 = lane & 31, hh = lane >> 5;
    const bool lat = item < NBATCH * NKV * (SEQ / 128);
    int b, kvh, qb, qrow0;
    if (lat) { b = item / (NKV * (SEQ / 128)); const int r = item % (NKV * (SEQ / 128)); kvh = r / (SEQ / 128); qb = r % (SEQ / 128); qrow0 = b * SEQ + qb * 128; }
    else { const int it = item - NBATCH * NKV * (SEQ / 128); b = it >> 2; kvh = (it >> 1) & 1; qb = it & 1; qrow0 = MLAT + b * CTXL + qb * 128; }
    const int crow0 = MLAT + b * CTXL;
    const int h = kvh * 4 + (wave >> 1), th = wave & 1;
    float mq = fabsf(F.q_norm_g[layer * HD + lane]), mk = fabsf(F.k_norm_g[layer * HD + lane]);
    mq = xmaxk<1>(mq); mq = xmaxk<2>(mq); mq = xmaxk<4>(mq); mq = xmaxk<8>(mq); mq = xmaxk<16>(mq); mq = xmaxk<32>(mq);
    mk = xmaxk<1>(mk); mk = xmaxk<2>(mk); mk = xmaxk<4>(mk); mk = xmaxk<8>(mk); mk = xmaxk<16>(mk); mk = xmaxk<32>(mk);
    const float shift = 8.0f * 1.03f * 1.4426950408889634f * mq * mk, negshift = -shift;
    bf16x8_t qf[2][4];
#pragma unroll
    for (int s = 0; s < 2; ++s) { const bf16* qp = F.u + (size_t)(qrow0 + 64 * th + 32 * s + r32) * DIN + OFF_Q + h * HD + 8 * hh;
#pragma unroll
        for (int ds = 0; ds < 4; ++ds) qf[s][ds] = *(const bf16x8_t*)(qp + 16 * ds); }
    f32x16 o[2][2];
#pragma unroll
    for (int s = 0; s < 2; ++s)
#pragma unroll
        for (int db = 0; db < 2; ++db)
#pragma unroll
            for (int r = 0; r < 16; ++r) o[s][db][r] = 0.f;
    float lsum[2] = {0.f, 0.f};
    const int qi0 = 64 * th + r32;
    const int kfo = r32 * KSTR + hh * 16;
    const int vfo = (4 * hh + ((lane & 15) >> 2)) * VSTR + (16 * ((lane >> 4) & 1) + 4 * (lane & 3)) * 2;
    const LAS unsigned char* L = F.lds;
    bf16x8_t ka[4];
    if (lat) {
        const int s_lo = (qb == 0) ? 128 : 0, s_hi = (qb == SEQ / 128 - 1) ? 256 : 384;
        {
            const int row_s0 = b * SEQ + 128 * (qb - 1);
            v4u kr[6], vr[6];
#pragma unroll
            for (int i = 0; i < 6; ++i) { const int idx = F.tid + 512 * i, key = idx >> 3, c = idx & 7; const int keyc = (key >= s_lo && key < s_hi) ? key : 128;
                const bf16* src = F.u + (size_t)(row_s0 + keyc) * DIN + kvh * HD + 8 * c; kr[i] = *(const v4u*)(src + OFF_K); vr[i] = *(const v4u*)(src + OFF_V); }
            __syncthreads();
#pragma unroll
            for (int i = 0; i < 6; ++i) { const int idx = F.tid + 512 * i, key = idx >> 3, c = idx & 7;
                *(LAS v4u*)(F.lds + key * KSTR + 16 * c) = kr[i]; *(LAS v4u*)(F.lds + ATT_VA + key * VSTR + 16 * c) = vr[i]; }
        }
        __syncthreads();
        {
            const LAS unsigned char* k0 = L + ((qb > 0) ? 64 * th : 128) * KSTR + kfo;
#pragma unroll
            for (int ds = 0; ds < 4; ++ds) ka[ds] = *(const LAS bf16x8_t*)(k0 + ds * 32);
        }
        if (qb > 0) {
#pragma unroll 1
            for (int hk = 2 * th; hk < 4; ++hk) attn_half_tile<1>(ka, L + (32 * hk + 32) * KSTR + kfo, L + ATT_VA + (32 * hk) * VSTR + vfo, qf, o, lsum, negshift, hh, 32 * hk, qi0);
        }
#pragma unroll 1
        for (int hk = 0; hk < 4; ++hk) attn_half_tile<0>(ka, L + (128 + 32 * hk + 32) * KSTR + kfo, L + ATT_VA + (128 + 32 * hk) * VSTR + vfo, qf, o, lsum, negshift, hh, 0, 0);
        if (qb < SEQ / 128 - 1) {
#pragma unroll 1
            for (int hk = 0; hk < 2 * th + 2; ++hk) attn_half_tile<2>(ka, L + (256 + 32 * hk + 32) * KSTR + kfo, L + ATT_VA + (256 + 32 * hk) * VSTR + vfo, qf, o, lsum, negshift, hh, 32 * hk, qi0);
        }
    }
    {
        v4u kr[4], vr[4];
#pragma unroll
        for (int i = 0; i < 4; ++i) { const int idx = F.tid + 512 * i, key = idx >> 3, c = idx & 7;
            const bf16* src = F.u + (size_t)(crow0 + key) * DIN + kvh * HD + 8 * c; kr[i] = *(const v4u*)(src + OFF_K); vr[i] = *(const v4u*)(src + OFF_V); }
        __syncthreads();
#pragma unroll
        for (int i = 0; i < 4; ++i) { const int idx = F.tid + 512 * i, key = idx >> 3, c = idx & 7;
            *(LAS v4u*)(F.lds + key * KSTR + 16 * c) = kr[i]; *(LAS v4u*)(F.lds + ATT_VB + key * VSTR + 16 * c) = vr[i]; }
    }
    __syncthreads();
#pragma unroll
    for (int ds = 0; ds < 4; ++ds) ka[ds] = *(const LAS bf16x8_t*)(L + kfo + ds * 32);
#pragma unroll 1
    for (int hk = 0; hk < 8; ++hk) attn_half_tile<0>(ka, L + (32 * hk + 32) * KSTR + kfo, L + ATT_VB + (32 * hk) * VSTR + vfo, qf, o, lsum, negshift, hh, 0, 0);
    const float sinkt = __builtin_amdgcn_exp2f(F.attn_sink[layer * NHEAD + h] * 1.4426950408889634f - shift);
    LAS float* lw = (LAS float*)(F.lds + ATT_LW + wave * 256);
    LAS bf16* stg = (LAS bf16*)(F.lds + ATT_OST + wave * 4096);
#pragma unroll
    for (int s = 0; s < 2; ++s) { const float lt = xadd32(lsum[s]) + sinkt; if (hh == 0) lw[s * 32 + r32] = 1.0f / lt; }
    LDS_WAIT(); asm volatile("" ::: "memory");
    int sb_w = ATT_OST + wave * 4096 + (4 * hh * 64 + r32) * 2, lb_r = ATT_LW + wave * 256 + 4 * hh * 4, sb_r = ATT_OST + wave * 4096 + ((lane >> 3) * 64 + (lane & 7) * 8) * 2;
    asm volatile("" : "+v"(sb_w), "+v"(lb_r), "+v"(sb_r));
#pragma unroll
    for (int s = 0; s < 2; ++s) {
#pragma unroll
        for (int r = 0; r < 16; ++r) { const int ro = (r & 3) + 8 * (r >> 2); const float inv = *(const LAS float*)(F.lds + lb_r + (s * 32 + ro) * 4);
#pragma unroll
            for (int db = 0; db < 2; ++db) *(LAS bf16*)(F.lds + sb_w + (ro * 64 + db * 32) * 2) = (bf16)f2bf(o[s][db][r] * inv); }
        LDS_WAIT(); asm volatile("" ::: "memory");
        bf16* yp = F.y + (size_t)(qrow0 + 64 * th + 32 * s + (lane >> 3)) * DM + 256 + h * HD + (lane & 7) * 8;
#pragma unroll
        for (int i = 0; i < 4; ++i) { const v4u v = *(const LAS v4u*)(F.lds + sb_r + i * 8 * 64 * 2); *(v4u*)(yp + (size_t)(i * 8) * DM) = v; }
        LDS_WAIT(); asm volatile("" ::: "memory");
    }
}
__device__ __forceinline__ void mixer_attn_phase(Frame& F, int layer) {
    const bool last = layer == NLAYER - 1;
    const int nunits = NBATCH * NKV * (SEQ / 128) + (last ? 0 : NBATCH * NKV * 2);
    for (int rep = 0; rep < REP_ATT; ++rep)
    for (int it = blockIdx.x; it < nunits; it += F.G) attn_unit(F, layer, it);
}
__device__ __forceinline__ void mixer_conv_phase(Frame& F, int layer) {
    const bool last = layer == NLAYER - 1;
    const int ntiles = (last ? MLAT : MTOT) / 64;
    const int nlat = MLAT / 64, nlr = (nlat - (int)blockIdx.x + F.G - 1) / F.G;
    for (int rep = 0; rep < REP_CONV; ++rep)
    for (int i = 0; ; ++i) { const int ti = (i < nlr) ? (int)blockIdx.x + i * F.G : nlat + (F.G - 1 - (int)blockIdx.x) + (i - nlr) * F.G; if (ti >= ntiles) break; conv_tile(F, layer, ti); }
}

constexpr int N_PHASES = 2 + 5 * NLAYER;
typedef const __attribute__((address_space(4))) Args* KArgs;
__device__ __forceinline__ void make_frame(Frame& F, KArgs a, LAS unsigned char* lds) {
    asm volatile("" : "+s"(a));
    F.lds = lds;
    { int t_ = threadIdx.x; asm volatile("" : "+v"(t_)); F.tid = t_; } F.lane = F.tid & 63; F.wave = __builtin_amdgcn_readfirstlane(F.tid >> 6);
    F.G = gridDim.x; { const int bx = blockIdx.x; F.vcu = (F.G % 8 == 0) ? (bx % 8) * (F.G / 8) + bx / 8 : bx; }
    F.x = a->in[0]; F.c = a->in[1]; F.ctx = a->in[2]; F.c_ctx = a->in[3]; F.w_mod = a->in[4]; F.b_mod = a->in[5]; F.norm1_g = a->in[6]; F.w_in = a->in[7];
    F.conv_a_w = a->in[8]; F.q_norm_g = a->in[9]; F.k_norm_g = a->in[10]; F.attn_sink = a->in[11]; F.conv_c_w = a->in[12]; F.conv_c_b = a->in[13]; F.ln_c_g = a->in[14]; F.ln_c_b = a->in[15];
    F.w_out = a->in[16]; F.norm2_g = a->in[17]; F.w_mlp1 = a->in[18]; F.w_mlp2 = a->in[19];
    F.out = a->out;
    unsigned char* ws = a->ws;
    F.modp = (float*)(ws + WS_MODP); F.mod = (float*)(ws + WS_MOD); F.bias1 = (float*)(ws + WS_BIAS1); F.bias2 = (float*)(ws + WS_BIAS2); F.rope = (float*)(ws + WS_ROPE);
    F.stat1 = (float*)(ws + WS_STAT1); F.stat2 = (float*)(ws + WS_STAT2); F.statc1 = (float*)(ws + WS_STATC1); F.statc2 = (float*)(ws + WS_STATC2); F.xc = (float*)(ws + WS_XC);
    F.win_t = (bf16*)(ws + WS_WIN); F.wout_t = (bf16*)(ws + WS_WOUT); F.w1_t = (bf16*)(ws + WS_W1); F.w2_t = (bf16*)(ws + WS_W2);
    F.xb = (bf16*)(ws + WS_XB); F.u = (bf16*)(ws + WS_U); F.y = (bf16*)(ws + WS_Y); F.h = (bf16*)(ws + WS_H);
}
__global__ void __launch_bounds__(NWAVES * 64, 2) mk_fwd(Args args_unused) {
    extern __shared__ __attribute__((aligned(16))) unsigned char lds[];
    LAS unsigned char* const ldsp = (LAS unsigned char*)lds;
    const KArgs ka = (KArgs)__builtin_amdgcn_kernarg_segment_ptr();
    const int tid0 = threadIdx.x;
    for (int u = tid0; u < (LDS_BYTES - LDSCTL_OFF) / 4; u += NWAVES * 64) ((LAS unsigned*)(ldsp + LDSCTL_OFF))[u] = 0u;
    __syncthreads();
    const int lo = ka->ph_lo, hi = ka->ph_hi;
#if MK_PER_PHASE
#define GRID_BAR() do { } while (0)
#else
    XcdBarrier bar = xcd_barrier_post((unsigned*)((gu32*)(ka->ws + WS_CTL) + CW_BAR), (volatile LAS unsigned*)(ldsp + MISC_OFF) + 8);
#define GRID_BAR() xcd_barrier(bar)
#endif
#define IN(k) (lo <= (k) && (k) < hi)
#define SEAM(k) do { if (IN(k) && IN((k) + 1)) GRID_BAR(); } while (0)
#if MK_PER_PHASE
#define SEAM_L(k) SEAM(k)
#else
#define SEAM_L(k) do { if (IN(k) && IN((k) + 1)) { if (((volatile LAS unsigned*)(ldsp + MISC_OFF))[12]) xcc_local_barrier(bar); else GRID_BAR(); } } while (0)
#endif

    for (int rep01 = 0; rep01 < REP_P01; ++rep01) {
#ifndef SKP0
    if (IN(0)) { Frame F; make_frame(F, ka, ldsp); p0_phase(F); }
#endif
    SEAM(0);
#ifndef SKP1
    if (IN(1)) { Frame F; make_frame(F, ka, ldsp); p1_phase(F); }
#endif
#if !MK_PER_PHASE
    if (rep01 == 0) { int t_ = threadIdx.x; asm volatile("" : "+v"(t_)); if (t_ == 0) (void)xb_add(&bar.bar[XB_XCCOF(__builtin_amdgcn_readfirstlane((int)blockIdx.x) & 255)], bar.x + 1u); }
#endif
    SEAM(1);
#if !MK_PER_PHASE
    if (rep01 == 0) {
        int t_ = threadIdx.x; asm volatile("" : "+v"(t_));
        volatile LAS unsigned* misc = (volatile LAS unsigned*)(ldsp + MISC_OFF);
        const unsigned G_ = gridDim.x;
        if (t_ < 256 && (unsigned)t_ < G_) { const unsigned a = xb_ld(&bar.bar[XB_XCCOF(t_)]), r = xb_ld(&bar.bar[XB_XCCOF(t_ & 7)]);
            bool bad = (a != r) || (a == 0u);
            if (t_ < 8) { const unsigned o = xb_ld(&bar.bar[XB_XCCOF((t_ + 1) & 7)]), o2 = xb_ld(&bar.bar[XB_XCCOF((t_ + 2) & 7)]), o3 = xb_ld(&bar.bar[XB_XCCOF((t_ + 3) & 7)]), o4 = xb_ld(&bar.bar[XB_XCCOF((t_ + 4) & 7)]);
                bad = bad || (o == a) || (o2 == a) || (o3 == a) || (o4 == a); }
            if (bad) misc[13] = 1u; }
        __syncthreads();
        if (t_ == 0) misc[12] = (misc[13] == 0u && (G_ % 8u) == 0u && G_ >= 16u && G_ <= 256u) ? 1u : 0u;
        __syncthreads();
    }
#endif
    }
#pragma unroll 1
    for (int layer = 0; layer < NLAYER; ++layer) {
        const int pb = 2 + 5 * layer; const bool last = layer == NLAYER - 1;
#ifndef SKG0
        if (IN(pb + 0)) for (int rep = 0; rep < REP_G0; ++rep) {
            Frame F; make_frame(F, ka, ldsp);
            const bf16* wv2 = F.win_t + (size_t)layer * 3 * DIN * DM + (size_t)2 * DIN * DM;
#if defined(PROBE_LDC)
            if (layer == 0) { pg8::Gemm g{F.h, F.win_t + (size_t)layer * 3 * DIN * DM, MLAT, DIN, DM, (size_t)DIN * DM * 2, PROBE_LDA}; pg8::StaticOrder S; S.init(MLAT, DIN, F.G, (int)blockIdx.x); pg8::EpiNormAct<0> Ed{F.h, PROBE_LDC, F.stat1, F.bias1 + (size_t)layer * 3 * DIN, DIN, DIN, pg8::EpiTabs{(LAS int*)(ldsp + EPI_US_OFF), (LAS float*)(ldsp + EPI_RS_OFF), (LAS float*)(ldsp + EPI_BT_OFF), (LAS float*)(ldsp + EPI_S_OFF), (LAS float*)(ldsp + EPI_B1_OFF)}, EPS};
                pg8::gemm_phase<pg8::EpiNormAct<0>, pg8::StaticOrder, true, true>(ldsp + RING_OFF, g, S, Ed); }
#endif
            ctx_gemm<0>(F, F.xb + (size_t)MLAT * DM, wv2, DM, last ? OFF_K / 64 : 0, last ? (OFF_C - OFF_K) / 64 : DIN / 64, F.u, DIN, F.statc1, F.bias1 + ((size_t)layer * 3 + 2) * DIN, nullptr, nullptr, nullptr, F.q_norm_g + layer * HD, F.k_norm_g + layer * HD);
            pg8::Gemm g{F.xb, F.win_t + (size_t)layer * 3 * DIN * DM, MLAT, DIN, DM, (size_t)DIN * DM * 2};
            pg8::StaticOrder S; S.init(MLAT, DIN, F.G, (int)blockIdx.x);
            pg8::EpiIn E{F.u, F.stat1, F.bias1 + (size_t)layer * 3 * DIN, F.q_norm_g + layer * HD, F.k_norm_g + layer * HD, F.rope, pg8::EpiTabs{(LAS int*)(ldsp + EPI_US_OFF), (LAS float*)(ldsp + EPI_RS_OFF), (LAS float*)(ldsp + EPI_BT_OFF), (LAS float*)(ldsp + EPI_S_OFF), (LAS float*)(ldsp + EPI_B1_OFF)}, (LAS float*)(ldsp + EPI_P_OFF)  , EPS, QSCALE};
            pg8::gemm_phase<pg8::EpiIn, pg8::StaticOrder, true, true>(ldsp + RING_OFF, g, S, E);
        }
#endif
        SEAM(pb + 0);
#ifndef SKMX
        if (IN(pb + 1)) { for (int rep = 0; rep < REP_MIX; ++rep) { Frame F; make_frame(F, ka, ldsp); mixer_attn_phase(F, layer); } { Frame F; make_frame(F, ka, ldsp); mixer_conv_phase(F, layer); } }
#endif
        SEAM(pb + 1);
#ifndef SKG3
        if (IN(pb + 2)) {
            Frame F; make_frame(F, ka, ldsp);
            if (!last) ctx_gemm<1>(F, F.y + (size_t)MLAT * DM, F.wout_t + (size_t)layer * DM * DM, DM, 0, DM / 64, F.xb, DM, nullptr, F.mod + ((size_t)layer * 3 + 2) * MODW + 2 * DM, F.ctx, F.xc, F.statc2);
            pg8::Gemm g{F.y, F.wout_t + (size_t)layer * DM * DM, MLAT, DM, DM, 0};
            pg8::StaticOrder S; S.init(MLAT, DM, F.G, (int)blockIdx.x);
            for (int rep = 1; rep < REP_G2; ++rep) { pg8::EpiRes<false> E{F.xb, (bf16*)(ka->ws + WS_SCRATCH), nullptr, F.mod + (size_t)layer * 3 * MODW + 2 * DM, MODW, (float*)(ka->ws + WS_SCRATCH + 80 * MiB), (LAS float*)(ldsp + EPI_P_OFF)};
                pg8::gemm_phase<pg8::EpiRes<false>, pg8::StaticOrder, true, true>(ldsp + RING_OFF, g, S, E); }
            pg8::EpiRes<false> E{F.xb, F.xb, nullptr, F.mod + (size_t)layer * 3 * MODW + 2 * DM, MODW, F.stat2, (LAS float*)(ldsp + EPI_P_OFF)};
            pg8::gemm_phase<pg8::EpiRes<false>, pg8::StaticOrder, true, true>(ldsp + RING_OFF, g, S, E);
        }
#endif
        SEAM_L(pb + 2);
#ifndef SKG4
        if (IN(pb + 3)) for (int rep = 0; rep < REP_G4; ++rep) {
            Frame F; make_frame(F, ka, ldsp);
            int par = __builtin_amdgcn_readfirstlane(((int)blockIdx.x >> 3) & 1); asm volatile("" : "+s"(par));
#pragma unroll 1
            for (int pass = 0; pass < 2; ++pass) {
            if (pass == par) {
            if (!last) ctx_gemm<2>(F, F.xb + (size_t)MLAT * DM, F.w1_t + (size_t)layer * 3 * DFF * DM + (size_t)2 * DFF * DM, DM, 0, DFF / 64, F.h, DFF, F.statc2, F.bias2 + ((size_t)layer * 3 + 2) * DFF, nullptr, nullptr, nullptr);
            } else {
            pg8::Gemm g{F.xb, F.w1_t + (size_t)layer * 3 * DFF * DM, MLAT, DFF, DM, (size_t)DFF * DM * 2};
            pg8::StaticOrder S; S.init(MLAT, DFF, F.G, (int)blockIdx.x);
            pg8::EpiNormAct<1> E{F.h, DM, F.stat2, F.bias2 + (size_t)layer * 3 * DFF, DFF, DFF, pg8::EpiTabs{(LAS int*)(ldsp + EPI_US_OFF), (LAS float*)(ldsp + EPI_RS_OFF), (LAS float*)(ldsp + EPI_BT_OFF), (LAS float*)(ldsp + EPI_S_OFF), (LAS float*)(ldsp + EPI_B1_OFF)}, EPS, (size_t)MLAT * DM};
            pg8::gemm_phase<pg8::EpiNormAct<1>, pg8::StaticOrder, true, true>(ldsp + RING_OFF, g, S, E);
            } }
        }
#endif
        SEAM_L(pb + 3);
#ifndef SKG5
        if (IN(pb + 4)) {
            Frame F; make_frame(F, ka, ldsp);
            if (!last) ctx_gemm<1>(F, F.h + (size_t)MLAT * DFF, F.w2_t + (size_t)layer * DM * DFF, DFF, 0, DM / 64, F.xb, DM, nullptr, F.mod + ((size_t)layer * 3 + 2) * MODW + 5 * DM, F.xc, F.xc, F.statc1);
            pg8::Gemm g{F.h, F.w2_t + (size_t)layer * DM * DFF, MLAT, DM, DFF, 0, DM, (size_t)MLAT * DM * 2};
            pg8::StaticOrder S; S.init(MLAT, DM, F.G, (int)blockIdx.x);
            for (int rep = 1; rep < REP_G5; ++rep) { pg8::EpiRes<false> E{F.xb, (bf16*)(ka->ws + WS_SCRATCH), nullptr, F.mod + (size_t)layer * 3 * MODW + 5 * DM, MODW, (float*)(ka->ws + WS_SCRATCH + 80 * MiB), (LAS float*)(ldsp + EPI_P_OFF)};
                pg8::gemm_phase<pg8::EpiRes<false>, pg8::StaticOrder, true, true>(ldsp + RING_OFF, g, S, E); }
            if (!last) { pg8::EpiRes<false> E{F.xb, F.xb, nullptr, F.mod + (size_t)layer * 3 * MODW + 5 * DM, MODW, F.stat1, (LAS float*)(ldsp + EPI_P_OFF)};
                pg8::gemm_phase<pg8::EpiRes<false>, pg8::StaticOrder, true, true>(ldsp + RING_OFF, g, S, E); }
            else { pg8::EpiRes<true> E{F.xb, nullptr, F.out, F.mod + (size_t)layer * 3 * MODW + 5 * DM, MODW, nullptr, (LAS float*)(ldsp + EPI_P_OFF)};
                pg8::gemm_phase<pg8::EpiRes<true>, pg8::StaticOrder, true, true>(ldsp + RING_OFF, g, S, E); }
        }
#endif
        if (!last) SEAM(pb + 4);
    }
#undef IN
#undef SEAM
}

extern "C" void kernel_launch(void* const* d_in, const int* in_sizes, int n_in, void* d_out, int out_size, void* d_ws, size_t ws_size, hipStream_t stream) {
    static int grid = 0;
    if (grid == 0) {
        if (n_in != 20 || in_sizes[0] != MLAT * DM || out_size != MLAT * DM || ws_size < WS_END) {
            fprintf(stderr, "kernel_launch: unexpected shapes: n_in %d in0 %d out %d ws %zu (need >= %zu); nothing launched\n", n_in, n_in > 0 ? in_sizes[0] : -1, out_size, ws_size, (size_t)WS_END); grid = -1; return; }
        int dev = 0, cus = 0;
        if (hipGetDevice(&dev) != hipSuccess || hipDeviceGetAttribute(&cus, hipDeviceAttributeMultiprocessorCount, dev) != hipSuccess) { fprintf(stderr, "kernel_launch: device query failed\n"); grid = -1; return; }
        if (hipFuncSetAttribute((const void*)mk_fwd, hipFuncAttributeMaxDynamicSharedMemorySize, LDS_BYTES) != hipSuccess) { fprintf(stderr, "kernel_launch: hipFuncSetAttribute failed\n"); grid = -1; return; }
        int per_cu = 0;
        if (hipOccupancyMaxActiveBlocksPerMultiprocessor(&per_cu, (const void*)mk_fwd, NWAVES * 64, LDS_BYTES) != hipSuccess || per_cu < 1)
            fprintf(stderr, "kernel_launch: note: occupancy query reports %d workgroups per CU\n", per_cu);
        (void)hipGetLastError();
        grid = cus;
    }
    if (grid < 0) return;
    if (hipMemsetAsync((char*)d_ws + WS_CTL, 0, CTL_ZERO_BYTES, stream) != hipSuccess) { fprintf(stderr, "kernel_launch: memset failed\n"); return; }
    Args a{};
    for (int i = 0; i < 20; ++i) a.in[i] = (const float*)d_in[i];
    a.out = (float*)d_out; a.ws = (unsigned char*)d_ws;
#if MK_PER_PHASE
    for (int ph = 0; ph < N_PHASES; ++ph) {
        a.ph_lo = ph; a.ph_hi = ph + 1;
        hipLaunchKernelGGL(mk_fwd, dim3(grid), dim3(NWAVES * 64), LDS_BYTES, stream, a);
    }
#else
    a.ph_lo = 0; a.ph_hi = N_PHASES;
    hipLaunchKernelGGL(mk_fwd, dim3(grid), dim3(NWAVES * 64), LDS_BYTES, stream, a);
#endif
    const hipError_t le = hipPeekAtLastError();
    if (le != hipSuccess) fprintf(stderr, "kernel_launch: launch failed: %s\n", hipGetErrorName(le));
}
```

Baseline: 1.678 ms.

## Store mixer projection U in 256-column panels and drop XCC-local barriers

The combined input-projection buffer U changes from row-major with 2048 columns to eight column panels of 256 columns each. The GEMM epilogue, context GEMM, conv and attention loaders are all updated to the panel indexing, so each consumer reads a contiguous narrow panel rather than striding across wide rows. The change also removes the XCC-local barrier path and its detection logic, using full grid barriers at the MLP seams, and shrinks the workspace and barrier-word region. The panel layout can improve locality for the per-head-group readers, while the grid barriers may cost more synchronisation than the local ones did.

```diff
diff --git a/kernel.hip b/kernel.hip
--- a/kernel.hip
+++ b/kernel.hip
@@ -137,6 +137,7 @@
     }
 };
 
+constexpr size_t UPANEL = (size_t)33280 * 256;
 struct EpiIn {
     static constexpr bool PERM = true, AFTER_DRAIN = false;
     bf16_t* U; const float* stat; const float* bias; const float* qg; const float* kg; const float* rope; EpiTabs T; PG8_LAS float* RT; float eps, qscale;
@@ -163,7 +164,7 @@
             for (int ai = 0; ai < 2; ++ai)
 #pragma unroll
                 for (int m = 0; m < 4; ++m) { const int rl = ai * HALF + wr * 64 + m * 16 + fr; const float rs = Sr[ai * HALF + m * 16];
-                    bf16_t* rowp = U + (size_t)(u.pm * BM + rl) * 2048 + col0;
+                    bf16_t* rowp = U + (size_t)u.pn * UPANEL + (size_t)(u.pm * BM + rl) * 256 + (col0 & 255);
 #pragma unroll
                     for (int bj = 0; bj < 2; ++bj) { const f32x4 v0 = acc[ai][bj][m][0] * rs + bv[bj][0], v1 = acc[ai][bj][m][1] * rs + bv[bj][1];
                         u32x4 w; w.x = cvt_pk_bf16(v0[0], v0[1]); w.y = cvt_pk_bf16(v0[2], v0[3]); w.z = cvt_pk_bf16(v1[0], v1[1]); w.w = cvt_pk_bf16(v1[2], v1[3]);
@@ -197,7 +198,7 @@
                     ss += (v0[0] * v0[0] + v0[1] * v0[1]) + (v0[2] * v0[2] + v0[3] * v0[3]) + (v1[0] * v1[0] + v1[1] * v1[1]) + (v1[2] * v1[2] + v1[3] * v1[3]); }
                 ss = xadd<16>(ss); ss = xadd<32>(ss);
                 const float rn = __builtin_amdgcn_rsqf(ss * (1.0f / 64.0f) + eps);
-                bf16_t* rowp = U + (size_t)row * 2048 + col0;
+                bf16_t* rowp = U + (size_t)u.pn * UPANEL + (size_t)row * 256 + (col0 & 255);
 #pragma unroll
                 for (int bj = 0; bj < 2; ++bj) { const f32x4 v0 = acc[ai][bj][m][0] * rs + bv[bj][0], v1 = acc[ai][bj][m][1] * rs + bv[bj][1];
                     float x[8] = {v0[0], v0[1], v0[2], v0[3], v1[0], v1[1], v1[2], v1[3]};
@@ -385,6 +386,9 @@
 constexpr int DM = 1024, DIN = 2048, DFF = 4096, SEQ = 16384, NBATCH = 2, CTXL = 256, NLAYER = 2;
 constexpr int MLAT = NBATCH * SEQ, MCTX = NBATCH * CTXL, MTOT = MLAT + MCTX;
 constexpr int OFF_Q = 768, OFF_K = 1280, OFF_V = 1408, OFF_C = 1536;
+constexpr size_t UPS = (size_t)MTOT * 256;
+static_assert(UPS == pg8::UPANEL, "U panel size");
+__host__ __device__ __forceinline__ size_t u_idx(int row, int col) { return (size_t)(col >> 8) * UPS + (size_t)row * 256 + (size_t)(col & 255); }
 constexpr int NHEAD = 8, NKV = 2, HD = 64;
 constexpr float EPS = 1e-6f;
 constexpr int MODW = 6 * DM;
@@ -392,7 +396,7 @@
 constexpr float QSCALE = 0.125f * 1.4426950408889634f;
 
 constexpr size_t MiB = 1u << 20;
-constexpr size_t WS_CTL = 0, CTL_ZERO_BYTES = 36864;
+constexpr size_t WS_CTL = 0, CTL_ZERO_BYTES = 32768;
 constexpr size_t WS_MODP = 1 * MiB;
 constexpr size_t WS_MOD = 3 * MiB;
 constexpr size_t WS_BIAS1 = 3 * MiB + 256 * 1024;
@@ -409,13 +413,13 @@
 constexpr size_t WS_W2 = 84 * MiB;
 constexpr size_t WS_XB = 100 * MiB;
 constexpr size_t WS_U = 165 * MiB;
-constexpr size_t WS_Y = 425 * MiB;
+constexpr size_t WS_Y = 295 * MiB;
 constexpr size_t WS_H = 165 * MiB;
-constexpr size_t WS_END = 491 * MiB;
-constexpr size_t WS_SCRATCH = 491 * MiB;
-static_assert(WS_H + (size_t)MTOT * DFF * 2 <= WS_Y && WS_Y + (size_t)MTOT * DM * 2 <= WS_END && WS_U + (size_t)MTOT * DIN * 2 <= WS_Y && WS_XB + (size_t)MTOT * DM * 2 <= WS_U, "ws map");
+constexpr size_t WS_END = 425 * MiB;
+constexpr size_t WS_SCRATCH = 425 * MiB;
+static_assert(WS_H + (size_t)MTOT * DFF * 2 <= WS_END && WS_Y + (size_t)MTOT * DM * 2 <= WS_END && WS_U + (size_t)MTOT * DIN * 2 <= WS_Y && WS_XB + (size_t)MTOT * DM * 2 <= WS_U, "ws map");
 constexpr int CW_BAR = 4096;
-static_assert((CW_BAR + 4224) * 4 <= (int)CTL_ZERO_BYTES, "barrier words inside the per-call memset");
+static_assert((CW_BAR + 3456) * 4 <= (int)CTL_ZERO_BYTES, "barrier words inside the per-call memset");
 
 constexpr int RING_OFF = 0, RING_BYTES = 131072;
 constexpr int LDSCTL_OFF = RING_BYTES, MISC_OFF = LDSCTL_OFF + 320;
@@ -453,10 +457,7 @@
 #define XB_XGEN(j)  (2304 + 64 * (j))
 #define XB_TOP      3328
 #define XB_TOPGEN   3392
-#define XB_LSUB(j)  (3456 + 16 * (j))
-#define XB_LGEN(j)  (3712 + 16 * (j))
-#define XB_XCCOF(i) (3968 + (i))
-#define XCD_BAR_WORDS 4224
+#define XCD_BAR_WORDS 3456
 #define XB_SPIN_CAP (1u << 18)
 __device__ __forceinline__ unsigned xb_ld(unsigned* p)              { return __hip_atomic_load(p, __ATOMIC_RELAXED, __HIP_MEMORY_SCOPE_AGENT); }
 __device__ __forceinline__ unsigned xb_add(unsigned* p, unsigned v) { return __hip_atomic_fetch_add(p, v, __ATOMIC_RELAXED, __HIP_MEMORY_SCOPE_AGENT); }
@@ -511,23 +512,6 @@
     __syncthreads();
 }
 
-__device__ __forceinline__ void xcc_local_barrier(const XcdBarrier& b) {
-    asm volatile("s_waitcnt vmcnt(0)" ::: "memory");
-    __syncthreads();
-    if (threadIdx.x == 0) {
-        unsigned* bar = b.bar;
-        __builtin_amdgcn_s_waitcnt(0);
-        const unsigned nloc = b.st[0];
-        const unsigned old = xb_add(&bar[XB_LSUB(b.x)], 1u);
-        const unsigned gen = old / nloc;
-        if (old + 1u == (gen + 1u) * nloc) { xb_add(&bar[XB_LGEN(b.x)], 1u); }
-        else { XB_SPIN(xb_ld(&bar[XB_LGEN(b.x)]) == gen, bar); }
-        __builtin_amdgcn_fence(__ATOMIC_ACQUIRE, "agent");
-        asm volatile("s_waitcnt vmcnt(0)" ::: "memory");
-    }
-    __syncthreads();
-}
-
 struct Args {
     const float* in[20]; float* out; unsigned char* ws; int ph_lo, ph_hi;
 };
@@ -730,7 +714,8 @@
 #pragma unroll
                 for (int e = 0; e < 4; ++e) { const float a = fmaxf(v0[e], 0.f), b = fmaxf(v1[e], 0.f); v0[e] = a * a; v1[e] = b * b; } }
             v4u w; w.x = pk2(v0[0], v0[1]); w.y = pk2(v0[2], v0[3]); w.z = pk2(v1[0], v1[1]); w.w = pk2(v1[2], v1[3]);
-            *(v4u*)(O + (size_t)(MLAT + row) * ldo + col) = w;
+            if (MODE == 0) *(v4u*)(O + u_idx(MLAT + row, col)) = w;
+            else *(v4u*)(O + (size_t)(MLAT + row) * ldo + col) = w;
         } else {
             const f32x4 g0 = *(const f32x4*)(vecp + col), g1 = *(const f32x4*)(vecp + col + 4);
             const f32x4 a0 = *(const f32x4*)(xi + (size_t)row * DM + col), a1 = *(const f32x4*)(xi + (size_t)row * DM + col + 4);
@@ -758,16 +743,16 @@
     LAS bf16* ob = (LAS bf16*)(F.lds + RING_OFF + CV_OB);
     LAS float* st = (LAS float*)(F.lds + RING_OFF + CV_ST);
     int cg_ = tid & 31; asm volatile("" : "+v"(cg_)); const int cg = cg_;
-    const char* ub = (const char*)F.u;
+    const char* ub = (const char*)F.u; constexpr unsigned UPB = (unsigned)(UPS * 2);
     v4u zv[6], zg[6]; bool zok[6];
 #pragma unroll
     for (int i = 0; i < 6; ++i) { const int rr = (tid >> 5) + 16 * i, row = r0 - 15 + rr; zok[i] = (rr < 94) && (row >= s0) && (row < s1);
-        const unsigned off = (unsigned)(zok[i] ? row : r0) * (unsigned)(DIN * 2) + (unsigned)((OFF_C + 8 * cg) * 2); zv[i] = *(const v4u*)(ub + off); zg[i] = *(const v4u*)(ub + off + 512); }
+        const unsigned off = (unsigned)(OFF_C / 256) * UPB + (unsigned)(zok[i] ? row : r0) * 512u + (unsigned)(16 * cg); zv[i] = *(const v4u*)(ub + off); zg[i] = *(const v4u*)(ub + off + UPB); }
     const int rb = r0 + 4 * (tid >> 5);
     v4u ax[6], ac[6]; bool aok[6];
 #pragma unroll
     for (int k = 0; k < 6; ++k) { const int row = rb - 1 + k; aok[k] = (row >= s0) && (row < s1);
-        const unsigned off = (unsigned)(aok[k] ? row : r0) * (unsigned)(DIN * 2) + (unsigned)(16 * cg); ax[k] = *(const v4u*)(ub + off); ac[k] = *(const v4u*)(ub + off + 1024); }
+        const unsigned off = (unsigned)(aok[k] ? row : r0) * 512u + (unsigned)(16 * cg); ax[k] = *(const v4u*)(ub + off); ac[k] = *(const v4u*)(ub + off + 2u * UPB); }
     __syncthreads();
 #pragma unroll
     for (int i = 0; i < 6; ++i) { const int rr = (tid >> 5) + 16 * i; float a[8], g[8]; unpack8(zv[i], a); unpack8(zg[i], g);
@@ -778,7 +763,7 @@
     {
         v4u ab[4];
 #pragma unroll
-        for (int k = 0; k < 4; ++k) ab[k] = *(const v4u*)(ub + (unsigned)(rb + k) * (unsigned)(DIN * 2) + (unsigned)(512 + 16 * cg));
+        for (int k = 0; k < 4; ++k) ab[k] = *(const v4u*)(ub + UPB + (unsigned)(rb + k) * 512u + (unsigned)(16 * cg));
         const float* wa = F.conv_a_w + (size_t)layer * 3 * 256 + 8 * cg;
         float w0[8], w1[8], w2[8];
 #pragma unroll
@@ -859,8 +844,8 @@
 
 __device__ __forceinline__ void attn_stage(Frame& F, int row0, int nkeys, int kvh, int voff) {
     for (int idx = F.tid; idx < nkeys * 8; idx += NWAVES * 64) { const int key = idx >> 3, c = idx & 7;
-        const bf16* src = F.u + (size_t)(row0 + key) * DIN + kvh * HD + 8 * c;
-        const v4u kv = *(const v4u*)(src + OFF_K), vv = *(const v4u*)(src + OFF_V);
+        const bf16* src = F.u + u_idx(row0 + key, OFF_K + kvh * HD + 8 * c);
+        const v4u kv = *(const v4u*)(src), vv = *(const v4u*)(src + (OFF_V - OFF_K));
         *(LAS v4u*)(F.lds + key * KSTR + 16 * c) = kv; *(LAS v4u*)(F.lds + voff + key * VSTR + 16 * c) = vv; }
 }
 template <int MASK> __device__ __forceinline__ void attn_half_tile(bf16x8_t (&ka)[4], const LAS unsigned char* kpn_, const LAS unsigned char* vp_, const bf16x8_t (&qf)[2][4], f32x16 (&o)[2][2], float (&lsum)[2], float negshift, int hh, int kb, int qi0) {
@@ -920,7 +905,7 @@
     const float shift = 8.0f * 1.03f * 1.4426950408889634f * mq * mk, negshift = -shift;
     bf16x8_t qf[2][4];
 #pragma unroll
-    for (int s = 0; s < 2; ++s) { const bf16* qp = F.u + (size_t)(qrow0 + 64 * th + 32 * s + r32) * DIN + OFF_Q + h * HD + 8 * hh;
+    for (int s = 0; s < 2; ++s) { const bf16* qp = F.u + u_idx(qrow0 + 64 * th + 32 * s + r32, OFF_Q + h * HD + 8 * hh);
 #pragma unroll
         for (int ds = 0; ds < 4; ++ds) qf[s][ds] = *(const bf16x8_t*)(qp + 16 * ds); }
     f32x16 o[2][2];
@@ -943,7 +928,7 @@
             v4u kr[6], vr[6];
 #pragma unroll
             for (int i = 0; i < 6; ++i) { const int idx = F.tid + 512 * i, key = idx >> 3, c = idx & 7; const int keyc = (key >= s_lo && key < s_hi) ? key : 128;
-                const bf16* src = F.u + (size_t)(row_s0 + keyc) * DIN + kvh * HD + 8 * c; kr[i] = *(const v4u*)(src + OFF_K); vr[i] = *(const v4u*)(src + OFF_V); }
+                const bf16* src = F.u + u_idx(row_s0 + keyc, OFF_K + kvh * HD + 8 * c); kr[i] = *(const v4u*)(src); vr[i] = *(const v4u*)(src + (OFF_V - OFF_K)); }
             __syncthreads();
 #pragma unroll
             for (int i = 0; i < 6; ++i) { const int idx = F.tid + 512 * i, key = idx >> 3, c = idx & 7;
@@ -970,7 +955,7 @@
         v4u kr[4], vr[4];
 #pragma unroll
         for (int i = 0; i < 4; ++i) { const int idx = F.tid + 512 * i, key = idx >> 3, c = idx & 7;
-            const bf16* src = F.u + (size_t)(crow0 + key) * DIN + kvh * HD + 8 * c; kr[i] = *(const v4u*)(src + OFF_K); vr[i] = *(const v4u*)(src + OFF_V); }
+            const bf16* src = F.u + u_idx(crow0 + key, OFF_K + kvh * HD + 8 * c); kr[i] = *(const v4u*)(src); vr[i] = *(const v4u*)(src + (OFF_V - OFF_K)); }
         __syncthreads();
 #pragma unroll
         for (int i = 0; i < 4; ++i) { const int idx = F.tid + 512 * i, key = idx >> 3, c = idx & 7;
@@ -1049,11 +1034,6 @@
 #endif
 #define IN(k) (lo <= (k) && (k) < hi)
 #define SEAM(k) do { if (IN(k) && IN((k) + 1)) GRID_BAR(); } while (0)
-#if MK_PER_PHASE
-#define SEAM_L(k) SEAM(k)
-#else
-#define SEAM_L(k) do { if (IN(k) && IN((k) + 1)) { if (((volatile LAS unsigned*)(ldsp + MISC_OFF))[12]) xcc_local_barrier(bar); else GRID_BAR(); } } while (0)
-#endif
 
     for (int rep01 = 0; rep01 < REP_P01; ++rep01) {
 #ifndef SKP0
@@ -1063,25 +1043,7 @@
 #ifndef SKP1
     if (IN(1)) { Frame F; make_frame(F, ka, ldsp); p1_phase(F); }
 #endif
-#if !MK_PER_PHASE
-    if (rep01 == 0) { int t_ = threadIdx.x; asm volatile("" : "+v"(t_)); if (t_ == 0) (void)xb_add(&bar.bar[XB_XCCOF(__builtin_amdgcn_readfirstlane((int)blockIdx.x) & 255)], bar.x + 1u); }
-#endif
     SEAM(1);
-#if !MK_PER_PHASE
-    if (rep01 == 0) {
-        int t_ = threadIdx.x; asm volatile("" : "+v"(t_));
-        volatile LAS unsigned* misc = (volatile LAS unsigned*)(ldsp + MISC_OFF);
-        const unsigned G_ = gridDim.x;
-        if (t_ < 256 && (unsigned)t_ < G_) { const unsigned a = xb_ld(&bar.bar[XB_XCCOF(t_)]), r = xb_ld(&bar.bar[XB_XCCOF(t_ & 7)]);
-            bool bad = (a != r) || (a == 0u);
-            if (t_ < 8) { const unsigned o = xb_ld(&bar.bar[XB_XCCOF((t_ + 1) & 7)]), o2 = xb_ld(&bar.bar[XB_XCCOF((t_ + 2) & 7)]), o3 = xb_ld(&bar.bar[XB_XCCOF((t_ + 3) & 7)]), o4 = xb_ld(&bar.bar[XB_XCCOF((t_ + 4) & 7)]);
-                bad = bad || (o == a) || (o2 == a) || (o3 == a) || (o4 == a); }
-            if (bad) misc[13] = 1u; }
-        __syncthreads();
-        if (t_ == 0) misc[12] = (misc[13] == 0u && (G_ % 8u) == 0u && G_ >= 16u && G_ <= 256u) ? 1u : 0u;
-        __syncthreads();
-    }
-#endif
     }
 #pragma unroll 1
     for (int layer = 0; layer < NLAYER; ++layer) {
@@ -1118,11 +1080,11 @@
             pg8::gemm_phase<pg8::EpiRes<false>, pg8::StaticOrder, true, true>(ldsp + RING_OFF, g, S, E);
         }
 #endif
-        SEAM_L(pb + 2);
+        SEAM(pb + 2);
 #ifndef SKG4
         if (IN(pb + 3)) for (int rep = 0; rep < REP_G4; ++rep) {
             Frame F; make_frame(F, ka, ldsp);
-            int par = __builtin_amdgcn_readfirstlane(((int)blockIdx.x >> 3) & 1); asm volatile("" : "+s"(par));
+            int par = ((int)blockIdx.x >> 3) & 1; asm volatile("" : "+s"(par));
 #pragma unroll 1
             for (int pass = 0; pass < 2; ++pass) {
             if (pass == par) {
@@ -1135,7 +1097,7 @@
             } }
         }
 #endif
-        SEAM_L(pb + 3);
+        SEAM(pb + 3);
 #ifndef SKG5
         if (IN(pb + 4)) {
             Frame F; make_frame(F, ka, ldsp);
```

Measured after the change: 1.675 ms, median of 3. About the same (-0.2%).
